# Kernel optimization log

Measured on AMD Instinct MI355X. Metric: run time of the kernel, lower is better.

The kernel has to match this reference:

```python
"""Hybrid interleaved decoder trunk: 4 consecutive layers, causal over all positions.

Layer i uses token mixer (i mod 4): 0 short gated conv, 1 multi-head latent attention,
2 sliding-window GQA with sinks and the shared T5 relative bias, 3 forgetting attention.
Every layer is a macaron block:
  x += 1/2 SwiGLU(rms(x)); x += W_out[mixer(u_mix) | memattn(u_mem)], u = rms(x) @ W_in; x += 1/2 SwiGLU(rms(x))
where one combined input projection per layer feeds the mixer head groups and 4 memory
cross-attention heads, and one output projection merges their concatenated outputs.
Inputs: x (BATCH, SEQ, D_MODEL), mem (BATCH, 256, D_MODEL), plus learned parameters.
Output: (BATCH, SEQ, D_MODEL).
"""
import math
import jax, jax.numpy as jnp
from jax import lax
import numpy as np

D_MODEL = 2048
BATCH = 4
SEQ = 2048
DEPTH = 4

N_MIXERS = 4
N_LAYERS_A = (DEPTH + N_MIXERS - 1) // N_MIXERS
N_LAYERS_B = (DEPTH + N_MIXERS - 2) // N_MIXERS
N_LAYERS_C = (DEPTH + N_MIXERS - 3) // N_MIXERS
N_LAYERS_D = (DEPTH + N_MIXERS - 4) // N_MIXERS

MEM_LEN = 256
D_FF = 5632
RMS_EPS = 1e-6
BLOCK = 128

MEM_HEADS = 4
MEM_HEAD_DIM = 128
MEM_WIDTH = MEM_HEADS * MEM_HEAD_DIM

CONV_WIDTH = D_MODEL
CONV_K = 3
CONV_IN = 3 * CONV_WIDTH

MLA_HEADS = 16
MLA_Q_RANK = 512
MLA_KV_RANK = 512
MLA_NOPE = 128
MLA_ROPE = 64
MLA_V = 128
MLA_QK = MLA_NOPE + MLA_ROPE
MLA_IN = MLA_Q_RANK + MLA_KV_RANK + MLA_ROPE
ROPE_THETA = 10000.0

SWA_Q_HEADS = 32
SWA_KV_HEADS = 4
SWA_HEAD_DIM = 64
WINDOW = 128
SWA_IN = (SWA_Q_HEADS + 2 * SWA_KV_HEADS) * SWA_HEAD_DIM
REL_BUCKETS = 32
REL_MAX_DIST = 128

FOX_HEADS = 32
FOX_HEAD_DIM = 64
FOX_WIDTH = FOX_HEADS * FOX_HEAD_DIM
FOX_IN = 3 * FOX_WIDTH + FOX_HEADS


def rms_norm(x, g):
    xf = x.astype(jnp.float32)
    y = xf * lax.rsqrt(jnp.mean(xf * xf, axis=-1, keepdims=True) + RMS_EPS)
    return (y * g.astype(jnp.float32)).astype(x.dtype)


def swiglu(h, w_gate, w_up, w_down):
    return (jax.nn.silu(h @ w_gate) * (h @ w_up)) @ w_down


def rope(t, pos):
    half = t.shape[-1] // 2
    inv = ROPE_THETA ** (-jnp.arange(half, dtype=jnp.float32) / half)
    ang = pos.astype(jnp.float32)[:, None] * inv
    cos = jnp.cos(ang)[:, None, :]
    sin = jnp.sin(ang)[:, None, :]
    t1 = t[..., :half].astype(jnp.float32)
    t2 = t[..., half:].astype(jnp.float32)
    return jnp.concatenate([t1 * cos - t2 * sin, t1 * sin + t2 * cos], axis=-1).astype(t.dtype)


def t5_causal_bucket(dist):
    exact = REL_BUCKETS // 2
    d = np.maximum(dist, 0)
    log_b = exact + (np.log(np.maximum(d, 1) / exact) / np.log(REL_MAX_DIST / exact)
                     * (REL_BUCKETS - exact)).astype(np.int32)
    log_b = np.minimum(log_b, REL_BUCKETS - 1)
    return np.where(d < exact, d, log_b).astype(np.int32)


def causal_attention_blocks(q, k, v, scale, log_f_cum=None):
    """Dense causal softmax attention swept over 128-query blocks.
    q, k (B, S, H, dq); v (B, S, H, dv); log_f_cum (B, S, H) cumulative log forget gates or None.
    With log_f_cum, logit[t, s] += c[t] - c[s] = sum_{s<j<=t} log f_j."""
    b, s, h, _ = q.shape
    nblk = s // BLOCK
    k_pos = jnp.arange(s)
    c_bhs = None if log_f_cum is None else log_f_cum.astype(jnp.float32).transpose(0, 2, 1)

    def one_block(i):
        start = i * BLOCK
        qb = lax.dynamic_slice_in_dim(q, start, BLOCK, axis=1)
        logits = jnp.einsum('bqhd,bkhd->bhqk', qb, k, preferred_element_type=jnp.float32) * scale
        if c_bhs is not None:
            cq = lax.dynamic_slice_in_dim(c_bhs, start, BLOCK, axis=2)
            logits = logits + (cq[..., :, None] - c_bhs[..., None, :])
        q_pos = start + jnp.arange(BLOCK)
        mask = k_pos[None, :] <= q_pos[:, None]
        logits = jnp.where(mask, logits, -jnp.inf)
        p = jax.nn.softmax(logits, axis=-1).astype(v.dtype)
        return jnp.einsum('bhqk,bkhd->bqhd', p, v)

    out = lax.map(one_block, jnp.arange(nblk))
    return out.swapaxes(0, 1).reshape(b, s, h, v.shape[-1])


def sliding_window_attention(q, k, v, sinks, rel_bias):
    """Banded causal GQA, window WINDOW (<= BLOCK), learned per-head sinks, T5 relative bias.
    q (B, S, Hq, d); k, v (B, S, Hkv, d); sinks (Hq,); rel_bias (REL_BUCKETS, Hq)."""
    b, s, hq, d = q.shape
    hkv = k.shape[2]
    g = hq // hkv
    nblk = s // BLOCK
    qb = q.reshape(b, nblk, BLOCK, hkv, g, d)

    def band(t):
        tb = t.reshape(b, nblk, BLOCK, hkv, d)
        prev = jnp.pad(tb, ((0, 0), (1, 0), (0, 0), (0, 0), (0, 0)))[:, :-1]
        return jnp.concatenate([prev, tb], axis=2)

    kb, vb = band(k), band(v)
    logits = jnp.einsum('bnqhgd,bnkhd->bnhgqk', qb, kb,
                        preferred_element_type=jnp.float32) * (1.0 / math.sqrt(d))
    dist = np.arange(BLOCK)[:, None] + BLOCK - np.arange(2 * BLOCK)[None, :]
    in_window = (dist >= 0) & (dist < WINDOW)
    bias = rel_bias.astype(jnp.float32)[t5_causal_bucket(dist)]
    bias = bias.reshape(BLOCK, 2 * BLOCK, hkv, g).transpose(2, 3, 0, 1)
    key_valid = (np.arange(nblk)[:, None] * BLOCK - BLOCK + np.arange(2 * BLOCK)[None, :]) >= 0
    mask = in_window[None] & key_valid[:, None, :]
    logits = jnp.where(mask[None, :, None, None], logits + bias, -jnp.inf)
    sink = sinks.astype(jnp.float32).reshape(hkv, g)[None, None, :, :, None, None]
    sink = jnp.broadcast_to(sink, logits.shape[:-1] + (1,))
    probs = jax.nn.softmax(jnp.concatenate([logits, sink], axis=-1), axis=-1)[..., :-1]
    out = jnp.einsum('bnhgqk,bnkhd->bnqhgd', probs.astype(v.dtype), vb)
    return out.reshape(b, s, hq, d)


def memory_attention(mq, mk, mv):
    logits = jnp.einsum('bshd,bmhd->bhsm', mq, mk,
                        preferred_element_type=jnp.float32) * (1.0 / math.sqrt(MEM_HEAD_DIM))
    p = jax.nn.softmax(logits, axis=-1).astype(mv.dtype)
    return jnp.einsum('bhsm,bmhd->bshd', p, mv)


def short_conv_mixer(u, conv_w):
    s = u.shape[1]
    gb, gc, xt = jnp.split(u, 3, axis=-1)
    z = gc * xt
    zp = jnp.pad(z, ((0, 0), (CONV_K - 1, 0), (0, 0)))
    conv = zp[:, 0:s] * conv_w[0]
    for tap in range(1, CONV_K):
        conv = conv + zp[:, tap:tap + s] * conv_w[tap]
    return gb * conv


def mla_mixer(u, q_a_norm, w_q_b, kv_a_norm, w_kv_b, q_norm, k_norm):
    b, s, _ = u.shape
    q_lat = u[..., :MLA_Q_RANK]
    kv_lat = u[..., MLA_Q_RANK:MLA_Q_RANK + MLA_KV_RANK]
    k_rope = u[..., MLA_Q_RANK + MLA_KV_RANK:].reshape(b, s, 1, MLA_ROPE)
    q = (rms_norm(q_lat, q_a_norm) @ w_q_b).reshape(b, s, MLA_HEADS, MLA_QK)
    kv = (rms_norm(kv_lat, kv_a_norm) @ w_kv_b).reshape(b, s, MLA_HEADS, MLA_NOPE + MLA_V)
    k_nope, v = kv[..., :MLA_NOPE], kv[..., MLA_NOPE:]
    pos = jnp.arange(s)
    q_nope = rms_norm(q[..., :MLA_NOPE], q_norm[:MLA_NOPE])
    q_rot = rope(rms_norm(q[..., MLA_NOPE:], q_norm[MLA_NOPE:]), pos)
    k_nope = rms_norm(k_nope, k_norm[:MLA_NOPE])
    k_rot = rope(rms_norm(k_rope, k_norm[MLA_NOPE:]), pos)
    k_rot = jnp.broadcast_to(k_rot, (b, s, MLA_HEADS, MLA_ROPE))
    q_full = jnp.concatenate([q_nope, q_rot], axis=-1)
    k_full = jnp.concatenate([k_nope, k_rot], axis=-1)
    out = causal_attention_blocks(q_full, k_full, v, 1.0 / math.sqrt(MLA_QK))
    return out.reshape(b, s, MLA_HEADS * MLA_V)


def swa_mixer(u, q_norm, k_norm, sinks, rel_bias):
    b, s, _ = u.shape
    nq = SWA_Q_HEADS * SWA_HEAD_DIM
    nk = SWA_KV_HEADS * SWA_HEAD_DIM
    q = rms_norm(u[..., :nq].reshape(b, s, SWA_Q_HEADS, SWA_HEAD_DIM), q_norm)
    k = rms_norm(u[..., nq:nq + nk].reshape(b, s, SWA_KV_HEADS, SWA_HEAD_DIM), k_norm)
    v = u[..., nq + nk:].reshape(b, s, SWA_KV_HEADS, SWA_HEAD_DIM)
    out = sliding_window_attention(q, k, v, sinks, rel_bias)
    return out.reshape(b, s, nq)


def fox_mixer(u, b_f, q_norm, k_norm):
    b, s, _ = u.shape
    q = rms_norm(u[..., :FOX_WIDTH].reshape(b, s, FOX_HEADS, FOX_HEAD_DIM), q_norm)
    k = rms_norm(u[..., FOX_WIDTH:2 * FOX_WIDTH].reshape(b, s, FOX_HEADS, FOX_HEAD_DIM), k_norm)
    v = u[..., 2 * FOX_WIDTH:3 * FOX_WIDTH].reshape(b, s, FOX_HEADS, FOX_HEAD_DIM)
    f_logit = u[..., 3 * FOX_WIDTH:].astype(jnp.float32) + b_f.astype(jnp.float32)
    log_f_cum = jnp.cumsum(jax.nn.log_sigmoid(f_logit), axis=1)
    out = causal_attention_blocks(q, k, v, 1.0 / math.sqrt(FOX_HEAD_DIM), log_f_cum)
    return out.reshape(b, s, FOX_WIDTH)


def setup_inputs(seed: int = 0) -> dict:
    key = jax.random.key(seed)
    keys = iter(jax.random.split(key, 64))

    def nrm(shape, fan_in):
        return jax.random.normal(next(keys), shape, jnp.float32) * (fan_in ** -0.5)

    def gain(shape):
        return 1.0 + 0.1 * jax.random.normal(next(keys), shape, jnp.float32)

    d, f = D_MODEL, D_FF
    inp = {}
    inp["x"] = jax.random.normal(next(keys), (BATCH, SEQ, d), jnp.float32)
    inp["mem"] = jax.random.normal(next(keys), (BATCH, MEM_LEN, d), jnp.float32)
    inp["norm_ffn1"] = gain((DEPTH, d))
    inp["ffn1_w_gate"] = nrm((DEPTH, d, f), d)
    inp["ffn1_w_up"] = nrm((DEPTH, d, f), d)
    inp["ffn1_w_down"] = nrm((DEPTH, f, d), f)
    inp["norm_mix"] = gain((DEPTH, d))
    inp["norm_ffn2"] = gain((DEPTH, d))
    inp["ffn2_w_gate"] = nrm((DEPTH, d, f), d)
    inp["ffn2_w_up"] = nrm((DEPTH, d, f), d)
    inp["ffn2_w_down"] = nrm((DEPTH, f, d), f)
    inp["norm_mem"] = gain((DEPTH, d))
    inp["mem_w_kv"] = nrm((DEPTH, d, 2 * MEM_WIDTH), d)
    inp["mem_q_norm"] = gain((DEPTH, MEM_HEAD_DIM))
    inp["mem_k_norm"] = gain((DEPTH, MEM_HEAD_DIM))
    inp["conv_w_in"] = nrm((N_LAYERS_A, d, CONV_IN + MEM_WIDTH), d)
    inp["conv_w"] = nrm((N_LAYERS_A, CONV_K, CONV_WIDTH), CONV_K)
    inp["conv_w_out"] = nrm((N_LAYERS_A, CONV_WIDTH + MEM_WIDTH, d), CONV_WIDTH + MEM_WIDTH)
    inp["mla_w_in"] = nrm((N_LAYERS_B, d, MLA_IN + MEM_WIDTH), d)
    inp["mla_q_a_norm"] = gain((N_LAYERS_B, MLA_Q_RANK))
    inp["mla_w_q_b"] = nrm((N_LAYERS_B, MLA_Q_RANK, MLA_HEADS * MLA_QK), MLA_Q_RANK)
    inp["mla_kv_a_norm"] = gain((N_LAYERS_B, MLA_KV_RANK))
    inp["mla_w_kv_b"] = nrm((N_LAYERS_B, MLA_KV_RANK, MLA_HEADS * (MLA_NOPE + MLA_V)), MLA_KV_RANK)
    inp["mla_q_norm"] = gain((N_LAYERS_B, MLA_QK))
    inp["mla_k_norm"] = gain((N_LAYERS_B, MLA_QK))
    inp["mla_w_out"] = nrm((N_LAYERS_B, MLA_HEADS * MLA_V + MEM_WIDTH, d), MLA_HEADS * MLA_V + MEM_WIDTH)
    inp["swa_w_in"] = nrm((N_LAYERS_C, d, SWA_IN + MEM_WIDTH), d)
    inp["swa_q_norm"] = gain((N_LAYERS_C, SWA_HEAD_DIM))
    inp["swa_k_norm"] = gain((N_LAYERS_C, SWA_HEAD_DIM))
    inp["swa_sinks"] = 0.5 * jax.random.normal(next(keys), (N_LAYERS_C, SWA_Q_HEADS), jnp.float32)
    swa_out_in = SWA_Q_HEADS * SWA_HEAD_DIM + MEM_WIDTH
    inp["swa_w_out"] = nrm((N_LAYERS_C, swa_out_in, d), swa_out_in)
    inp["rel_bias"] = 0.5 * jax.random.normal(next(keys), (REL_BUCKETS, SWA_Q_HEADS), jnp.float32)
    inp["fox_w_in"] = nrm((N_LAYERS_D, d, FOX_IN + MEM_WIDTH), d)
    inp["fox_b_f"] = jax.random.uniform(next(keys), (N_LAYERS_D, FOX_HEADS), jnp.float32, 1.0, 4.0)
    inp["fox_q_norm"] = gain((N_LAYERS_D, FOX_HEAD_DIM))
    inp["fox_k_norm"] = gain((N_LAYERS_D, FOX_HEAD_DIM))
    inp["fox_w_out"] = nrm((N_LAYERS_D, FOX_WIDTH + MEM_WIDTH, d), FOX_WIDTH + MEM_WIDTH)
    return inp


def reference(x, mem, norm_ffn1, ffn1_w_gate, ffn1_w_up, ffn1_w_down, norm_mix,
              norm_ffn2, ffn2_w_gate, ffn2_w_up, ffn2_w_down,
              norm_mem, mem_w_kv, mem_q_norm, mem_k_norm,
              conv_w_in, conv_w, conv_w_out,
              mla_w_in, mla_q_a_norm, mla_w_q_b, mla_kv_a_norm, mla_w_kv_b, mla_q_norm, mla_k_norm, mla_w_out,
              swa_w_in, swa_q_norm, swa_k_norm, swa_sinks, swa_w_out, rel_bias,
              fox_w_in, fox_b_f, fox_q_norm, fox_k_norm, fox_w_out):
    b, s, _ = x.shape
    m_len = mem.shape[1]
    for i in range(DEPTH):
        kind, occ = i % N_MIXERS, i // N_MIXERS
        x = x + 0.5 * swiglu(rms_norm(x, norm_ffn1[i]), ffn1_w_gate[i], ffn1_w_up[i], ffn1_w_down[i])
        h = rms_norm(x, norm_mix[i])
        if kind == 0:
            u = h @ conv_w_in[occ]
            mix = short_conv_mixer(u[..., :-MEM_WIDTH], conv_w[occ])
            w_out = conv_w_out[occ]
        elif kind == 1:
            u = h @ mla_w_in[occ]
            mix = mla_mixer(u[..., :-MEM_WIDTH], mla_q_a_norm[occ], mla_w_q_b[occ], mla_kv_a_norm[occ],
                            mla_w_kv_b[occ], mla_q_norm[occ], mla_k_norm[occ])
            w_out = mla_w_out[occ]
        elif kind == 2:
            u = h @ swa_w_in[occ]
            mix = swa_mixer(u[..., :-MEM_WIDTH], swa_q_norm[occ], swa_k_norm[occ], swa_sinks[occ], rel_bias)
            w_out = swa_w_out[occ]
        else:
            u = h @ fox_w_in[occ]
            mix = fox_mixer(u[..., :-MEM_WIDTH], fox_b_f[occ], fox_q_norm[occ], fox_k_norm[occ])
            w_out = fox_w_out[occ]
        mkv = (rms_norm(mem, norm_mem[i]) @ mem_w_kv[i]).reshape(b, m_len, 2, MEM_HEADS, MEM_HEAD_DIM)
        mk = rms_norm(mkv[:, :, 0], mem_k_norm[i])
        mv = mkv[:, :, 1]
        mq = rms_norm(u[..., -MEM_WIDTH:].reshape(b, s, MEM_HEADS, MEM_HEAD_DIM), mem_q_norm[i])
        mem_out = memory_attention(mq, mk, mv).reshape(b, s, MEM_WIDTH)
        x = x + jnp.concatenate([mix, mem_out], axis=-1) @ w_out
        x = x + 0.5 * swiglu(rms_norm(x, norm_ffn2[i]), ffn2_w_gate[i], ffn2_w_up[i], ffn2_w_down[i])
    return x
```

## Files before the change

### kernel.hip

```cpp
#include <hip/hip_runtime.h>
#include <cstdio>
#include <cstdint>

#ifndef MK_ONE_LAUNCH
#define MK_ONE_LAUNCH 1
#endif

#define LAS __attribute__((address_space(3)))
typedef unsigned short bf16_t;
typedef short bf16x8 __attribute__((ext_vector_type(8)));
typedef float f32x4 __attribute__((ext_vector_type(4)));
typedef float f32x16 __attribute__((ext_vector_type(16)));
typedef unsigned u32x4 __attribute__((ext_vector_type(4)));
typedef unsigned u32x2 __attribute__((ext_vector_type(2)));

constexpr int D_MODEL = 2048, BATCH = 4, SEQ = 2048, MTOK = BATCH * SEQ, D_FF = 5632, MEM_LEN = 256, MMEM = BATCH * MEM_LEN;
constexpr int N_GU = 2 * D_FF;
constexpr int NIN0 = 6656, NIN1 = 1792, NIN2 = 3072, NIN3 = 6912;
constexpr int K_OUT = 2560;
constexpr float RMS_EPS = 1e-6f;
constexpr float LOG2E = 1.4426950408889634f;

constexpr size_t MiB = 1u << 20;
constexpr size_t WS_CTL = 0, CTL_ZERO_BYTES = 1 * MiB;
constexpr size_t WS_PSUM = 1 * MiB, WS_UPS = 2 * MiB, WS_PSMEM = 3 * MiB, WS_CB = 4 * MiB;
constexpr size_t WS_XB = 8 * MiB, WS_MEMB = 40 * MiB, WS_MKV = 44 * MiB, WS_MK = 52 * MiB, WS_MVT = 56 * MiB;
constexpr size_t WS_CAT = 60 * MiB, WS_HID = 100 * MiB, WS_U = 188 * MiB, WS_QM = 296 * MiB, WS_KVM = 344 * MiB;
constexpr size_t WS_KBUF = 408 * MiB, WS_VTBUF = 456 * MiB;
constexpr size_t WS_WGU = 488 * MiB;
constexpr size_t WS_WD = 840 * MiB;
constexpr size_t WS_WIN0 = 1016 * MiB, WS_WIN1 = 1042 * MiB, WS_WIN2 = 1049 * MiB, WS_WIN3 = 1061 * MiB;
constexpr size_t WS_WOUT = 1088 * MiB;
constexpr size_t WS_WQB = 1128 * MiB, WS_WKVB = 1131 * MiB, WS_WMKV = 1135 * MiB, WS_END = 1151 * MiB;
constexpr size_t WGU_BYTES = (size_t)N_GU * D_MODEL * 2, WD_BYTES = (size_t)D_MODEL * D_FF * 2, WOUT_BYTES = (size_t)D_MODEL * K_OUT * 2;
static_assert(WGU_BYTES == 44 * MiB && WD_BYTES == 22 * MiB && WOUT_BYTES == 10 * MiB, "weight sizes");

enum { I_X = 0, I_MEM, I_NORM_FFN1, I_F1G, I_F1U, I_F1D, I_NORM_MIX, I_NORM_FFN2, I_F2G, I_F2U, I_F2D, I_NORM_MEM, I_MEM_WKV, I_MEM_QN, I_MEM_KN,
       I_CONV_WIN, I_CONV_W, I_CONV_WOUT, I_MLA_WIN, I_MLA_QAN, I_MLA_WQB, I_MLA_KVAN, I_MLA_WKVB, I_MLA_QN, I_MLA_KN, I_MLA_WOUT,
       I_SWA_WIN, I_SWA_QN, I_SWA_KN, I_SWA_SINKS, I_SWA_WOUT, I_REL_BIAS, I_FOX_WIN, I_FOX_BF, I_FOX_QN, I_FOX_KN, I_FOX_WOUT, N_INPUTS };

__device__ __forceinline__ unsigned pk2(float lo, float hi) {
    typedef __bf16 b2 __attribute__((ext_vector_type(2))); typedef float f2 __attribute__((ext_vector_type(2)));
    return __builtin_bit_cast(unsigned, __builtin_convertvector((f2){lo, hi}, b2)); }
__device__ __forceinline__ float bf_lo(unsigned w) { return __uint_as_float(w << 16); }
__device__ __forceinline__ float bf_hi(unsigned w) { return __uint_as_float(w & 0xffff0000u); }
__device__ __forceinline__ void unpack8(const u32x4 v, float (&f)[8]) {
    f[0] = bf_lo(v.x); f[1] = bf_hi(v.x); f[2] = bf_lo(v.y); f[3] = bf_hi(v.y); f[4] = bf_lo(v.z); f[5] = bf_hi(v.z); f[6] = bf_lo(v.w); f[7] = bf_hi(v.w); }
__device__ __forceinline__ u32x4 pack8(const float (&f)[8]) { u32x4 o; o.x = pk2(f[0], f[1]); o.y = pk2(f[2], f[3]); o.z = pk2(f[4], f[5]); o.w = pk2(f[6], f[7]); return o; }
#define GAS __attribute__((address_space(1)))
__device__ __forceinline__ const GAS char* uni_ptr(const char* p) {
    const unsigned long long v = (unsigned long long)p; const unsigned lo = __builtin_amdgcn_readfirstlane((unsigned)v), hi = __builtin_amdgcn_readfirstlane((unsigned)(v >> 32));
    return (const GAS char*)(((unsigned long long)hi << 32) | lo); }
__device__ __forceinline__ float rope_invf_turns(int i) {
    return __builtin_amdgcn_exp2f(-(float)i * (13.287712379549449f / 32.0f)) * 0.15915494309189535f; }
__device__ __forceinline__ void rope_cs(int pos, int i, float& c, float& s) {
    float t = (float)pos * rope_invf_turns(i); t = t - floorf(t); c = __builtin_amdgcn_cosf(t); s = __builtin_amdgcn_sinf(t); }

namespace pg8 {
constexpr int BM = 256, BK = 64, HALF = 128, HTB = HALF * BK * 2, STAGE_BYTES = 8 * HTB, NXCD = 8, WGM = 8;
__host__ __device__ __forceinline__ int lds_byte(int r, int c) { const int st = (r >> 4) * 2 + (c >> 5), rr = r & 15, cc = c & 31, ob = rr * 64 + cc * 2; return st * 1024 + (ob ^ (((ob >> 9) & 1) << 5)); }
__host__ __device__ __forceinline__ void stage_rc(int b, int& R, int& C) { const int st = b / 1024, sb = b % 1024, swz = sb ^ (((sb >> 9) & 1) << 5); R = (st >> 1) * 16 + swz / 64; C = (st & 1) * 32 + (swz % 64) / 2; }
__host__ __device__ __forceinline__ int perm32(int rho) { const int n = rho >> 4, i = rho & 15; return 8 * (i >> 2) + 4 * n + (i & 3); }
struct Unit { int pm, pn; };
struct Gemm { const bf16_t* A; const bf16_t* Bt; int M, N, K, lda; };
struct StaticOrder {
    int nM, nN, nwg, G, c;
    __host__ __device__ void init(int M, int N, int G_, int c_) { nM = M / BM; nN = N / BM; nwg = nM * nN; G = G_; c = c_; }
    __host__ __device__ bool next(int i, Unit& u) const {
        const long L = (long)i * G + c; if (L >= nwg) return false;
        int wgid = (int)L; { const int q = nwg / NXCD, r = nwg % NXCD, xcd = wgid % NXCD, off = wgid / NXCD; wgid = (xcd < r ? xcd * (q + 1) : r * (q + 1) + (xcd - r) * q) + off; }
        const int nig = WGM * nN, gid = wgid / nig, fm = gid * WGM, gsz = (nM - fm) < WGM ? (nM - fm) : WGM;
        u.pm = fm + ((wgid % nig) % gsz); u.pn = (wgid % nig) / gsz; return true;
    }
    __device__ __forceinline__ void a_ready(const Unit&) const {}
    __device__ __forceinline__ void done(const Unit&) const {}
};

template <int CNT>
__device__ __forceinline__ void rows_rstd(const float* ps, int pitch, int off, int row0, int fq, float inv_dim, float (&rs)[2][4]) {
    float t[2][4];
#pragma unroll
    for (int ai = 0; ai < 2; ++ai)
#pragma unroll
        for (int m = 0; m < 4; ++m) { const float* p = ps + (size_t)(row0 + ai * HALF + m * 16) * pitch + off + fq * (CNT / 4); float s = 0.f;
#pragma unroll
            for (int i = 0; i < CNT / 4; ++i) s += p[i];
            t[ai][m] = s; }
#pragma unroll
    for (int ai = 0; ai < 2; ++ai)
#pragma unroll
        for (int m = 0; m < 4; ++m) { float s = t[ai][m]; s += __shfl_xor(s, 16); s += __shfl_xor(s, 32); rs[ai][m] = 1.0f / sqrtf(s * inv_dim + RMS_EPS); }
}
__device__ __forceinline__ float silu_mul(float g, float u) { return g * __builtin_amdgcn_rcpf(1.0f + __builtin_amdgcn_exp2f(-g * LOG2E)) * u; }

struct EpiSwiGLU {
    static constexpr bool PERM = true, AFTER_DRAIN = false;
    bf16_t* H; const float* ps;
    __device__ __forceinline__ void operator()(const f32x4 (&acc)[2][2][4][2], const Unit& u, int wr, int wc, int fr, int fq) const {
        const int row0 = u.pm * BM + wr * 64 + fr, col0 = u.pn * 128 + wc * 32 + 8 * fq;
        float rs[2][4]; rows_rstd<32>(ps, 32, 0, row0, fq, 1.0f / D_MODEL, rs);
#pragma unroll
        for (int ai = 0; ai < 2; ++ai)
#pragma unroll
            for (int m = 0; m < 4; ++m) {
                const int row = row0 + ai * HALF + m * 16;
                const float r = rs[ai][m];
                const f32x4 g0 = acc[ai][0][m][0] * r, g1 = acc[ai][0][m][1] * r, u0 = acc[ai][1][m][0] * r, u1 = acc[ai][1][m][1] * r;
                u32x4 w;
                w.x = pk2(silu_mul(g0[0], u0[0]), silu_mul(g0[1], u0[1])); w.y = pk2(silu_mul(g0[2], u0[2]), silu_mul(g0[3], u0[3]));
                w.z = pk2(silu_mul(g1[0], u1[0]), silu_mul(g1[1], u1[1])); w.w = pk2(silu_mul(g1[2], u1[2]), silu_mul(g1[3], u1[3]));
                *(u32x4*)(H + (size_t)row * D_FF + col0) = w;
            }
    }
};
struct EpiResid {
    static constexpr bool PERM = false, AFTER_DRAIN = false;
    const float* base; float* out; bf16_t* xb; float* ps; float alpha;
    __device__ __forceinline__ void operator()(const f32x4 (&acc)[2][2][4][2], const Unit& u, int wr, int wc, int fr, int fq) const {
        const int row0 = u.pm * BM + wr * 64 + fr, col0 = u.pn * BM + wc * 32 + 4 * fq;
#pragma unroll
        for (int ai = 0; ai < 2; ++ai) {
            f32x4 bv[4][2][2];
#pragma unroll
            for (int m = 0; m < 4; ++m)
#pragma unroll
                for (int bj = 0; bj < 2; ++bj)
#pragma unroll
                    for (int n = 0; n < 2; ++n) bv[m][bj][n] = *(const f32x4*)(base + (size_t)(row0 + ai * HALF + m * 16) * D_MODEL + col0 + bj * HALF + n * 16);
#pragma unroll
            for (int m = 0; m < 4; ++m) {
                const int row = row0 + ai * HALF + m * 16; const size_t off = (size_t)row * D_MODEL + col0;
                float ss = 0.f;
#pragma unroll
                for (int bj = 0; bj < 2; ++bj)
#pragma unroll
                    for (int n = 0; n < 2; ++n) {
                        const f32x4 v = bv[m][bj][n] + acc[ai][bj][m][n] * alpha;
                        *(f32x4*)(out + off + bj * HALF + n * 16) = v;
                        u32x2 w; w.x = pk2(v[0], v[1]); w.y = pk2(v[2], v[3]);
                        *(u32x2*)(xb + off + bj * HALF + n * 16) = w;
                        ss += (v[0] * v[0] + v[1] * v[1]) + (v[2] * v[2] + v[3] * v[3]);
                    }
                ss += __shfl_xor(ss, 16); ss += __shfl_xor(ss, 32);
                if (fq == 0) ps[(size_t)row * 32 + u.pn * 4 + wc] = ss;
            }
        }
    }
};
template <int CNT, bool WPS> struct EpiScale {
    static constexpr bool PERM = true, AFTER_DRAIN = false;
    bf16_t* O; int ldo; const float* ps; int ps_pitch, ps_off; float inv_dim; float* ops;
    __device__ __forceinline__ void operator()(const f32x4 (&acc)[2][2][4][2], const Unit& u, int wr, int wc, int fr, int fq) const {
        const int row0 = u.pm * BM + wr * 64 + fr, col0 = u.pn * BM + wc * 32 + 8 * fq;
        float rs[2][4]; rows_rstd<CNT>(ps, ps_pitch, ps_off, row0, fq, inv_dim, rs);
#pragma unroll
        for (int ai = 0; ai < 2; ++ai)
#pragma unroll
            for (int m = 0; m < 4; ++m) {
                const int row = row0 + ai * HALF + m * 16;
                const float r = rs[ai][m];
                float ss = 0.f;
#pragma unroll
                for (int bj = 0; bj < 2; ++bj) {
                    const f32x4 v0 = acc[ai][bj][m][0] * r, v1 = acc[ai][bj][m][1] * r;
                    if (WPS) ss += (v0[0] * v0[0] + v0[1] * v0[1]) + (v0[2] * v0[2] + v0[3] * v0[3]) + (v1[0] * v1[0] + v1[1] * v1[1]) + (v1[2] * v1[2] + v1[3] * v1[3]);
                    u32x4 w; w.x = pk2(v0[0], v0[1]); w.y = pk2(v0[2], v0[3]); w.z = pk2(v1[0], v1[1]); w.w = pk2(v1[2], v1[3]);
                    *(u32x4*)(O + (size_t)row * ldo + col0 + bj * HALF) = w;
                }
                if (WPS) { ss += __shfl_xor(ss, 16); ss += __shfl_xor(ss, 32); if (fq == 0) ops[(size_t)row * 32 + u.pn * 4 + wc] = ss; }
            }
    }
};

template <class Epi, class Sched, bool ALIGN_EPI = true>
__device__ __forceinline__ void gemm_phase(LAS unsigned char* lds, const Gemm g, const Sched& S, const Epi& E) {
    const int tid = threadIdx.x, wid = __builtin_amdgcn_readfirstlane(tid >> 6), lane = tid & 63, wr = wid >> 2, wc = wid & 3, fr = lane & 15, fq = lane >> 4;
    const int K = g.K, nt = K / BK, lda = g.lda;
    unsigned voffA[2], voffB[2];
#pragma unroll
    for (int i = 0; i < 2; ++i) { int R, C; stage_rc(tid * 16 + i * 8192, R, C); const int Rb = Epi::PERM ? ((R & ~31) + perm32(R & 31)) : R;
        voffA[i] = (unsigned)(R * lda + C) * 2u; voffB[i] = (unsigned)(Rb * K + C) * 2u; }
    const size_t kstep = (size_t)(BK * 2);
    const size_t hstepA = (size_t)HALF * lda * 2, hstepB = (size_t)HALF * K * 2;
    const size_t tstepA = 2 * hstepA, tstepB = 2 * hstepB;
    const unsigned ldsw = (unsigned)wid * 1024u;
    const int aoff = lds_byte(wr * 64 + fr, fq * 8), boff = lds_byte(wc * 32 + fr, fq * 8);
#define PG8_SA(b, h) (((b) * 2 + (h)) * HTB)
#define PG8_SB(b, h) ((4 + (b) * 2 + (h)) * HTB)
#define PG8_STAGE(bufoff, gbase, voff) do { _Pragma("unroll") for (int _i = 0; _i < 2; ++_i) \
        __builtin_amdgcn_global_load_lds((const unsigned*)((const char*)(gbase) + (voff)[_i]), (LAS unsigned*)(lds + (bufoff) + ldsw + _i * 8192), 16, 0, 0); } while (0)
#define PG8_LDA(dst, b, h) do { _Pragma("unroll") for (int m = 0; m < 4; ++m) _Pragma("unroll") for (int k = 0; k < 2; ++k) dst[m][k] = *(const LAS bf16x8*)(lds + PG8_SA(b, h) + aoff + m * 2048 + k * 1024); } while (0)
#define PG8_LDB(dst, b, h) do { _Pragma("unroll") for (int n = 0; n < 2; ++n) _Pragma("unroll") for (int k = 0; k < 2; ++k) dst[n][k] = *(const LAS bf16x8*)(lds + PG8_SB(b, h) + boff + n * 2048 + k * 1024); } while (0)
#define PG8_MMA(ai, bj, At, Bt) do { __builtin_amdgcn_s_setprio(1); _Pragma("unroll") for (int m = 0; m < 4; ++m) _Pragma("unroll") for (int n = 0; n < 2; ++n) _Pragma("unroll") for (int k = 0; k < 2; ++k) \
        acc[ai][bj][m][n] = __builtin_amdgcn_mfma_f32_16x16x32_bf16(Bt[n][k], At[m][k], acc[ai][bj][m][n], 0, 0, 0); __builtin_amdgcn_s_setprio(0); } while (0)
#define PG8_WAIT_V(n) asm volatile("s_waitcnt vmcnt(" #n ")" ::: "memory")
#define PG8_WAIT_L(n) asm volatile("s_waitcnt lgkmcnt(" #n ")" ::: "memory")
#define PG8_BAR __builtin_amdgcn_s_barrier()
#define PG8_SCHED __builtin_amdgcn_sched_barrier(0)
    Unit cur, nxt; int ui = 0;
    if (!S.next(0, cur)) return;
    f32x4 acc[2][2][4][2];
#pragma unroll
    for (int a = 0; a < 2; ++a)
#pragma unroll
        for (int b = 0; b < 2; ++b)
#pragma unroll
            for (int m = 0; m < 4; ++m)
#pragma unroll
                for (int n = 0; n < 2; ++n) acc[a][b][m][n] = (f32x4){0.f, 0.f, 0.f, 0.f};
    bf16x8 At[4][2], B0[2][2], B1[2][2];
    const char* cA = (const char*)g.A + (size_t)cur.pm * tstepA; const char* cB = (const char*)g.Bt + (size_t)cur.pn * tstepB;
    S.a_ready(cur);
    PG8_STAGE(PG8_SB(0, 0), cB, voffB); PG8_STAGE(PG8_SB(0, 1), cB + hstepB, voffB); PG8_STAGE(PG8_SA(0, 0), cA, voffA); PG8_STAGE(PG8_SA(0, 1), cA + hstepA, voffA);
    if (wr == 1) PG8_BAR;
    PG8_WAIT_V(2); PG8_BAR;
    PG8_STAGE(PG8_SB(1, 0), cB + kstep, voffB); PG8_STAGE(PG8_SA(1, 0), cA + kstep, voffA); PG8_STAGE(PG8_SB(1, 1), cB + hstepB + kstep, voffB);
    PG8_WAIT_V(6); PG8_BAR;
    for (;;) {
        const bool has_next = S.next(ui + 1, nxt);
        const char* nA = has_next ? (const char*)g.A + (size_t)nxt.pm * tstepA : cA; const char* nB = has_next ? (const char*)g.Bt + (size_t)nxt.pn * tstepB : cB;
        for (int t = 0; t < nt; t += 2) {
            const bool last = (t == nt - 2);
            const char* a1 = cA + (size_t)(t + 1) * kstep;
            const char* a2 = last ? nA : cA + (size_t)(t + 2) * kstep; const char* b2 = last ? nB : cB + (size_t)(t + 2) * kstep;
            const char* a3 = a2 + kstep; const char* b3 = b2 + kstep;
            if (last && has_next) S.a_ready(nxt);
            PG8_LDB(B0, 0, 0); PG8_LDB(B1, 0, 1); PG8_SCHED; PG8_LDA(At, 0, 0); PG8_STAGE(PG8_SA(1, 1), a1 + hstepA, voffA);
            PG8_WAIT_V(8); PG8_WAIT_L(0); PG8_BAR; PG8_MMA(0, 0, At, B0); PG8_MMA(0, 1, At, B1); PG8_BAR; PG8_SCHED;
            PG8_LDA(At, 0, 1); PG8_STAGE(PG8_SB(0, 0), b2, voffB); PG8_STAGE(PG8_SB(0, 1), b2 + hstepB, voffB); PG8_STAGE(PG8_SA(0, 0), a2, voffA);
            PG8_WAIT_V(8); PG8_WAIT_L(0); PG8_BAR; PG8_MMA(1, 0, At, B0); PG8_MMA(1, 1, At, B1); PG8_BAR; PG8_SCHED;
            PG8_LDB(B0, 1, 0); PG8_LDB(B1, 1, 1); PG8_SCHED; PG8_LDA(At, 1, 0); PG8_STAGE(PG8_SA(0, 1), a2 + hstepA, voffA);
            PG8_WAIT_V(8); PG8_WAIT_L(0); PG8_BAR; PG8_MMA(0, 0, At, B0); PG8_MMA(0, 1, At, B1); PG8_BAR; PG8_SCHED;
            PG8_LDA(At, 1, 1); PG8_STAGE(PG8_SB(1, 0), b3, voffB); PG8_STAGE(PG8_SB(1, 1), b3 + hstepB, voffB); PG8_STAGE(PG8_SA(1, 0), a3, voffA);
            PG8_WAIT_V(8); PG8_WAIT_L(0); PG8_BAR; PG8_MMA(1, 0, At, B0); PG8_MMA(1, 1, At, B1); PG8_BAR; PG8_SCHED;
        }
        if constexpr (ALIGN_EPI) { if (wr == 0) PG8_BAR; }
        E(acc, cur, wr, wc, fr, fq); S.done(cur);
        if (!has_next) break;
#pragma unroll
        for (int a = 0; a < 2; ++a)
#pragma unroll
            for (int b = 0; b < 2; ++b)
#pragma unroll
                for (int m = 0; m < 4; ++m)
#pragma unroll
                    for (int n = 0; n < 2; ++n) acc[a][b][m][n] = (f32x4){0.f, 0.f, 0.f, 0.f};
        cur = nxt; cA = nA; cB = nB; ++ui;
        if constexpr (ALIGN_EPI) { if (wr == 1) PG8_BAR; }
    }
    PG8_WAIT_V(0);
    if constexpr (!ALIGN_EPI) { if (wr == 0) PG8_BAR; }
    PG8_BAR;
#undef PG8_SA
#undef PG8_SB
#undef PG8_STAGE
#undef PG8_LDA
#undef PG8_LDB
#undef PG8_MMA
#undef PG8_WAIT_V
#undef PG8_WAIT_L
#undef PG8_BAR
#undef PG8_SCHED
}
}

struct FaArgs {
    const bf16_t* Q; int q_pitch, q_col0, q_hstride;
    const bf16_t* K; const bf16_t* Vt; int Skv, kv_group, nheads;
    bf16_t* O; int o_pitch, o_col0;
    const float* qgain; const float* bias; const float* sinks; float qscale;
};
__device__ const unsigned char T5_BUCKET[128] = {
    0, 1, 2, 3, 4, 5, 6, 7, 8, 9, 10, 11, 12, 13, 14, 15, 16, 16, 16, 17, 17, 18, 18, 18, 19, 19, 19, 20, 20, 20, 20, 21, 21, 21, 21, 22, 22, 22, 22, 22, 23, 23, 23, 23, 23, 23,
    24, 24, 24, 24, 24, 24, 25, 25, 25, 25, 25, 25, 25, 26, 26, 26, 26, 26, 26, 26, 26, 27, 27, 27, 27, 27, 27, 27, 27, 27, 27, 28, 28, 28, 28, 28, 28, 28, 28, 28, 28,
    29, 29, 29, 29, 29, 29, 29, 29, 29, 29, 29, 29, 30, 30, 30, 30, 30, 30, 30, 30, 30, 30, 30, 30, 30, 30, 31, 31, 31, 31, 31, 31, 31, 31, 31, 31, 31, 31, 31, 31, 31};

template <int DQK, int DV, int MODE>
__device__ __forceinline__ void fa_unit(LAS unsigned char* lds, const FaArgs& A, const int b, const int h, const int qb) {
    constexpr int NKS = DQK / 16, NDB = DV / 32, KP = DQK + 8, VP = 68;
    constexpr int KBYTES = 64 * KP * 2, VBYTES = DV * VP * 2;
    constexpr int OFF_K = 0, OFF_V = 2 * KBYTES, OFF_B = OFF_V + 2 * VBYTES, OFF_TAB = OFF_B + 512;
    static_assert(OFF_TAB + 512 <= 131072, "FA LDS");
    constexpr int KCH = DQK / 8, KPT = 64 * KCH / 512, VPT = DV * 8 / 512;
    static_assert(KPT * 512 == 64 * KCH && VPT * 512 == DV * 8, "FA staging");
    const int tid = threadIdx.x, lane = tid & 63, w = __builtin_amdgcn_readfirstlane(tid >> 6), r = lane & 31, hh = lane >> 5;
    const int q0 = qb * 256, qw0 = q0 + w * 32, qpos = qw0 + r;
    const int bhk = (MODE == 1) ? b * (A.nheads / A.kv_group) + h / A.kv_group : b * A.nheads + h;

    bf16x8 Qf[NKS];
    {
        int opq = 0; asm volatile("" : "+v"(opq));
        const bf16_t* Qp = A.Q + (size_t)(b * SEQ + qpos) * A.q_pitch + A.q_col0 + h * A.q_hstride + 8 * hh;
        float qf[NKS][8];
#pragma unroll
        for (int ks = 0; ks < NKS; ++ks) { const u32x4 v = *(const u32x4*)(Qp + 16 * ks); unpack8(v, qf[ks]); }
        if constexpr (MODE == 0) {
            float sn = 0.f, sr = 0.f;
#pragma unroll
            for (int ks = 0; ks < 8; ++ks)
#pragma unroll
                for (int j = 0; j < 8; ++j) sn += qf[ks][j] * qf[ks][j];
#pragma unroll
            for (int ks = 8; ks < 12; ++ks)
#pragma unroll
                for (int j = 0; j < 8; ++j) sr += qf[ks][j] * qf[ks][j];
            sn += __shfl_xor(sn, 32); sr += __shfl_xor(sr, 32);
            const float rn = 1.0f / sqrtf(sn * (1.0f / 128.0f) + RMS_EPS), rr = 1.0f / sqrtf(sr * (1.0f / 64.0f) + RMS_EPS);
#pragma unroll
            for (int ks = 0; ks < 8; ++ks) {
                const f32x4 g0 = *(const f32x4*)(A.qgain + 16 * ks + 8 * hh), g1 = *(const f32x4*)(A.qgain + 16 * ks + 8 * hh + 4);
#pragma unroll
                for (int j = 0; j < 4; ++j) { qf[ks][j] *= rn * g0[j] * A.qscale; qf[ks][4 + j] *= rn * g1[j] * A.qscale; }
            }
#pragma unroll
            for (int ks = 8; ks < 10; ++ks) {
                const int i0 = 16 * (ks - 8) + 8 * hh;
                const f32x4 ga0 = *(const f32x4*)(A.qgain + 128 + i0), ga1 = *(const f32x4*)(A.qgain + 128 + i0 + 4);
                const f32x4 gb0 = *(const f32x4*)(A.qgain + 160 + i0), gb1 = *(const f32x4*)(A.qgain + 160 + i0 + 4);
#pragma unroll
                for (int j = 0; j < 8; ++j) {
                    const float ga = j < 4 ? ga0[j & 3] : ga1[j & 3], gb = j < 4 ? gb0[j & 3] : gb1[j & 3];
                    const float t1 = qf[ks][j] * rr * ga, t2 = qf[ks + 2][j] * rr * gb;
                    float c, s; rope_cs(qpos, i0 + j + opq, c, s);
                    qf[ks][j] = (t1 * c - t2 * s) * A.qscale; qf[ks + 2][j] = (t1 * s + t2 * c) * A.qscale;
                }
            }
        } else {
            float ss = 0.f;
#pragma unroll
            for (int ks = 0; ks < NKS; ++ks)
#pragma unroll
                for (int j = 0; j < 8; ++j) ss += qf[ks][j] * qf[ks][j];
            ss += __shfl_xor(ss, 32);
            const float rs = 1.0f / sqrtf(ss * (1.0f / DQK) + RMS_EPS) * A.qscale;
#pragma unroll
            for (int ks = 0; ks < NKS; ++ks) {
                const f32x4 g0 = *(const f32x4*)(A.qgain + 16 * ks + 8 * hh), g1 = *(const f32x4*)(A.qgain + 16 * ks + 8 * hh + 4);
#pragma unroll
                for (int j = 0; j < 4; ++j) { qf[ks][j] *= rs * g0[j]; qf[ks][4 + j] *= rs * g1[j]; }
            }
        }
#pragma unroll
        for (int ks = 0; ks < NKS; ++ks) Qf[ks] = __builtin_bit_cast(bf16x8, pack8(qf[ks]));
    }
    if constexpr (MODE == 1) { if (tid < 128) *(LAS float*)(lds + OFF_TAB + 4 * tid) = A.bias[(int)T5_BUCKET[tid] * 32 + h] * LOG2E; }

    int t_lo = 0, t_hi;
    if constexpr (MODE == 3) t_hi = A.Skv / 64; else t_hi = 4 * qb + 4;
    if constexpr (MODE == 1) { const int lowk = q0 - 127; t_lo = lowk > 0 ? lowk / 64 : 0; }
    const int nt = t_hi - t_lo;
    const bf16_t* Kg = A.K + (size_t)bhk * A.Skv * DQK;
    const bf16_t* Vg = A.Vt + (size_t)bhk * DV * A.Skv;
    const float* Bg = (MODE == 2) ? A.bias + (size_t)(b * A.nheads + h) * SEQ : nullptr;
    u32x4 kst[KPT], vst[VPT]; f32x4 bst = (f32x4){0.f, 0.f, 0.f, 0.f};
    unsigned koff[KPT], voff[VPT];
#pragma unroll
    for (int i = 0; i < KPT; ++i) { const int c = tid + 512 * i, row = c / KCH, cc = c % KCH; koff[i] = (unsigned)(row * DQK + cc * 8) * 2u; }
#pragma unroll
    for (int i = 0; i < VPT; ++i) { const int c = tid + 512 * i, d = c >> 3, cc = c & 7; voff[i] = (unsigned)(d * A.Skv + cc * 8) * 2u; }
#define FA_LOAD(t) do { const GAS char* _kt = uni_ptr((const char*)Kg + (size_t)(64 * (t)) * DQK * 2); const GAS char* _vt = uni_ptr((const char*)Vg + (size_t)(64 * (t)) * 2); \
        _Pragma("unroll") for (int _i = 0; _i < KPT; ++_i) kst[_i] = *(const GAS u32x4*)(_kt + koff[_i]); \
        _Pragma("unroll") for (int _i = 0; _i < VPT; ++_i) vst[_i] = *(const GAS u32x4*)(_vt + voff[_i]); \
        if (MODE == 2) { if (tid < 16) bst = *(const f32x4*)(Bg + 64 * (t) + 4 * tid); } } while (0)
#define FA_WRITE(buf) do { \
        _Pragma("unroll") for (int _i = 0; _i < KPT; ++_i) { const int _c = tid + 512 * _i, _row = _c / KCH, _cc = _c % KCH; *(LAS u32x4*)(lds + OFF_K + (buf) * KBYTES + (_row * KP + _cc * 8) * 2) = kst[_i]; } \
        _Pragma("unroll") for (int _i = 0; _i < VPT; ++_i) { const int _c = tid + 512 * _i, _d = _c >> 3, _cc = _c & 7; LAS unsigned char* _p = lds + OFF_V + (buf) * VBYTES + (_d * VP + _cc * 8) * 2; \
            *(LAS u32x2*)_p = (u32x2){vst[_i].x, vst[_i].y}; *(LAS u32x2*)(_p + 8) = (u32x2){vst[_i].z, vst[_i].w}; } \
        if (MODE == 2) { if (tid < 16) *(LAS f32x4*)(lds + OFF_B + (buf) * 256 + 16 * tid) = bst; } } while (0)

    f32x16 O[NDB];
#pragma unroll
    for (int db = 0; db < NDB; ++db)
#pragma unroll
        for (int i = 0; i < 16; ++i) O[db][i] = 0.f;
    float m_run = -1e30f, l_run = 0.f;
    FA_LOAD(t_lo);
    for (int it = 0; it < nt; ++it) {
        const int t = t_lo + it, buf = it & 1;
        FA_WRITE(buf);
        __syncthreads();
        if (it + 1 < nt) FA_LOAD(t + 1);
#pragma unroll
        for (int sub = 0; sub < 2; ++sub) {
            const int ks0 = 64 * t + 32 * sub;
            bool active = true;
            if constexpr (MODE == 0 || MODE == 2) active = (ks0 <= qw0 + 31);
            if constexpr (MODE == 1) active = (ks0 <= qw0 + 31) && (ks0 + 31 >= qw0 - 127);
            if (!active) continue;
            f32x16 s;
            if constexpr (MODE == 2) {
#pragma unroll
                for (int g = 0; g < 4; ++g) { const f32x4 bb = *(const LAS f32x4*)(lds + OFF_B + buf * 256 + (32 * sub + 8 * g + 4 * hh) * 4); s[4 * g] = bb[0]; s[4 * g + 1] = bb[1]; s[4 * g + 2] = bb[2]; s[4 * g + 3] = bb[3]; }
            } else if constexpr (MODE == 1) {
#pragma unroll
                for (int i = 0; i < 16; ++i) { int dist = qpos - (ks0 + (i & 3) + 8 * (i >> 2) + 4 * hh); dist = dist < 0 ? 0 : (dist > 127 ? 127 : dist); s[i] = *(const LAS float*)(lds + OFF_TAB + 4 * dist); }
            } else {
#pragma unroll
                for (int i = 0; i < 16; ++i) s[i] = 0.f;
            }
#pragma unroll
            for (int ks = 0; ks < NKS; ++ks) {
                const bf16x8 a = *(const LAS bf16x8*)(lds + OFF_K + buf * KBYTES + ((32 * sub + r) * KP + 16 * ks + 8 * hh) * 2);
                s = __builtin_amdgcn_mfma_f32_32x32x16_bf16(a, Qf[ks], s, 0, 0, 0);
            }
            if constexpr (MODE == 0 || MODE == 2) {
                if (ks0 + 31 > qw0) {
#pragma unroll
                    for (int i = 0; i < 16; ++i) { const int key = ks0 + (i & 3) + 8 * (i >> 2) + 4 * hh; if (key > qpos) s[i] = -__builtin_inff(); }
                }
            }
            if constexpr (MODE == 1) {
#pragma unroll
                for (int i = 0; i < 16; ++i) { const int key = ks0 + (i & 3) + 8 * (i >> 2) + 4 * hh; if ((unsigned)(qpos - key) >= 128u) s[i] = -__builtin_inff(); }
            }
            float mx = s[0];
#pragma unroll
            for (int i = 1; i < 16; ++i) mx = fmaxf(mx, s[i]);
            mx = fmaxf(mx, __shfl_xor(mx, 32));
            const float mnew = fmaxf(m_run, mx);
            const float alpha = __builtin_amdgcn_exp2f(m_run - mnew);
            m_run = mnew;
            float psum = 0.f;
#pragma unroll
            for (int i = 0; i < 16; ++i) { s[i] = __builtin_amdgcn_exp2f(s[i] - mnew); psum += s[i]; }
            l_run = l_run * alpha + psum;
#pragma unroll
            for (int db = 0; db < NDB; ++db)
#pragma unroll
                for (int i = 0; i < 16; ++i) O[db][i] *= alpha;
            bf16x8 P[2];
#pragma unroll
            for (int s2 = 0; s2 < 2; ++s2) { u32x4 pw; pw.x = pk2(s[8 * s2], s[8 * s2 + 1]); pw.y = pk2(s[8 * s2 + 2], s[8 * s2 + 3]); pw.z = pk2(s[8 * s2 + 4], s[8 * s2 + 5]); pw.w = pk2(s[8 * s2 + 6], s[8 * s2 + 7]); P[s2] = __builtin_bit_cast(bf16x8, pw); }
#pragma unroll
            for (int db = 0; db < NDB; ++db)
#pragma unroll
                for (int s2 = 0; s2 < 2; ++s2) {
                    const LAS unsigned char* vp = lds + OFF_V + buf * VBYTES + ((32 * db + r) * VP + 32 * sub + 16 * s2 + 4 * hh) * 2;
                    const u32x2 lo = *(const LAS u32x2*)vp, hi = *(const LAS u32x2*)(vp + 16);
                    const bf16x8 a = __builtin_bit_cast(bf16x8, (u32x4){lo.x, lo.y, hi.x, hi.y});
                    O[db] = __builtin_amdgcn_mfma_f32_32x32x16_bf16(a, P[s2], O[db], 0, 0, 0);
                }
        }
    }
#undef FA_LOAD
#undef FA_WRITE
    float l_tot = l_run + __shfl_xor(l_run, 32);
    if constexpr (MODE == 1) l_tot += __builtin_amdgcn_exp2f(A.sinks[h] * LOG2E - m_run);
    const float inv_l = 1.0f / l_tot;
    bf16_t* Op = A.O + (size_t)(b * SEQ + qpos) * A.o_pitch + A.o_col0 + h * DV;
#pragma unroll
    for (int db = 0; db < NDB; ++db)
#pragma unroll
        for (int g = 0; g < 4; ++g) {
            u32x2 wv; wv.x = pk2(O[db][4 * g] * inv_l, O[db][4 * g + 1] * inv_l); wv.y = pk2(O[db][4 * g + 2] * inv_l, O[db][4 * g + 3] * inv_l);
            *(u32x2*)(Op + 32 * db + 8 * g + 4 * hh) = wv;
        }
    __syncthreads();
}

template <int D>
__device__ __forceinline__ void headnorm_items(const bf16_t* src, int src_pitch, int src_col0, int src_hstride, int H, const float* gain,
                                               bf16_t* dst, int dst_D, int dst_d0, int S, int M, int gw, int NGW, int lane) {
    constexpr int LPI = D / 8, IPW = 64 / LPI;
    const int li = lane % LPI, sub = lane / LPI;
    const f32x4 g0 = *(const f32x4*)(gain + 8 * li), g1 = *(const f32x4*)(gain + 8 * li + 4);
    const int total = M * H;
    for (int it = gw * IPW + sub; it < total; it += NGW * IPW) {
        const int m = it / H, h = it % H;
        const u32x4 v = *(const u32x4*)(src + (size_t)m * src_pitch + src_col0 + h * src_hstride + 8 * li);
        float f[8]; unpack8(v, f);
        float ss = 0.f;
#pragma unroll
        for (int j = 0; j < 8; ++j) ss += f[j] * f[j];
#pragma unroll
        for (int o = 1; o < LPI; o <<= 1) ss += __shfl_xor(ss, o);
        const float rs = 1.0f / sqrtf(ss * (1.0f / D) + RMS_EPS);
#pragma unroll
        for (int j = 0; j < 4; ++j) { f[j] *= rs * g0[j]; f[4 + j] *= rs * g1[j]; }
        const int bb = m / S, s = m % S;
        *(u32x4*)(dst + ((size_t)(bb * H + h) * S + s) * dst_D + dst_d0 + 8 * li) = pack8(f);
    }
}
__device__ __forceinline__ void mla_krope_items(const bf16_t* src, int src_pitch, int col0, const float* gain, bf16_t* Kd, int gw, int NGW, int lane) {
    const int li = lane & 7, sub = lane >> 3;
    const f32x4 ga = *(const f32x4*)(gain + 4 * li), gb = *(const f32x4*)(gain + 32 + 4 * li);
    for (int m = gw * 8 + sub; m < MTOK; m += NGW * 8) {
        const u32x2 va = *(const u32x2*)(src + (size_t)m * src_pitch + col0 + 4 * li), vb = *(const u32x2*)(src + (size_t)m * src_pitch + col0 + 32 + 4 * li);
        float a[4] = {bf_lo(va.x), bf_hi(va.x), bf_lo(va.y), bf_hi(va.y)}, bq[4] = {bf_lo(vb.x), bf_hi(vb.x), bf_lo(vb.y), bf_hi(vb.y)};
        float ss = 0.f;
#pragma unroll
        for (int j = 0; j < 4; ++j) ss += a[j] * a[j] + bq[j] * bq[j];
        ss += __shfl_xor(ss, 1); ss += __shfl_xor(ss, 2); ss += __shfl_xor(ss, 4);
        const float rs = 1.0f / sqrtf(ss * (1.0f / 64.0f) + RMS_EPS);
        const int bb = m / SEQ, s = m % SEQ;
        float o1[4], o2[4];
#pragma unroll
        for (int j = 0; j < 4; ++j) { const float t1 = a[j] * rs * ga[j], t2 = bq[j] * rs * gb[j]; float c, sn; rope_cs(s, 4 * li + j, c, sn); o1[j] = t1 * c - t2 * sn; o2[j] = t1 * sn + t2 * c; }
        const u32x2 w1 = (u32x2){pk2(o1[0], o1[1]), pk2(o1[2], o1[3])}, w2 = (u32x2){pk2(o2[0], o2[1]), pk2(o2[2], o2[3])};
#pragma unroll
        for (int h = 0; h < 16; ++h) { bf16_t* kp = Kd + ((size_t)(bb * 16 + h) * SEQ + s) * 192 + 128; *(u32x2*)(kp + 4 * li) = w1; *(u32x2*)(kp + 32 + 4 * li) = w2; }
    }
}
__device__ __forceinline__ void vtrans_items(const bf16_t* src, int pitch, int col0, int hstride, int H, int DV, bf16_t* dst, int S, int B, LAS unsigned char* scr, int gw, int NGW, int lane) {
    const int ndb = DV / 32, ntb = S / 64, total = B * H * ntb * ndb;
    for (int it = gw; it < total; it += NGW) {
        const int dbk = it % ndb, tb = (it / ndb) % ntb, bh = it / (ndb * ntb), bb = bh / H, h = bh % H;
        u32x4 v[4];
#pragma unroll
        for (int i = 0; i < 4; ++i) { const int c = lane + 64 * i, tok = c >> 2, dc = c & 3; v[i] = *(const u32x4*)(src + (size_t)(bb * S + 64 * tb + tok) * pitch + col0 + h * hstride + 32 * dbk + 8 * dc); }
#pragma unroll
        for (int i = 0; i < 4; ++i) { const int c = lane + 64 * i, tok = c >> 2, dc = c & 3; const unsigned wv[4] = {v[i].x, v[i].y, v[i].z, v[i].w};
#pragma unroll
            for (int e = 0; e < 8; ++e) *(LAS unsigned short*)(scr + ((8 * dc + e) * 66 + tok) * 2) = (unsigned short)((e & 1) ? (wv[e >> 1] >> 16) : (wv[e >> 1] & 0xffffu)); }
        asm volatile("s_waitcnt lgkmcnt(0)" ::: "memory");
        const int d = lane & 31, half = lane >> 5;
        unsigned o[16];
#pragma unroll
        for (int i = 0; i < 16; ++i) o[i] = *(const LAS unsigned*)(scr + (d * 66 + 32 * half + 2 * i) * 2);
        bf16_t* dp = dst + ((size_t)(bh * DV + 32 * dbk + d)) * S + 64 * tb + 32 * half;
#pragma unroll
        for (int i = 0; i < 4; ++i) *(u32x4*)(dp + 8 * i) = (u32x4){o[4 * i], o[4 * i + 1], o[4 * i + 2], o[4 * i + 3]};
        asm volatile("s_waitcnt lgkmcnt(0)" ::: "memory");
    }
}
__device__ __forceinline__ void conv_items(const bf16_t* u, const float* cw, bf16_t* cat, int gt, int NT) {
    const int total = MTOK * (D_MODEL / 8);
    for (int it = gt; it < total; it += NT) {
        const int m = it / (D_MODEL / 8), c8 = (it % (D_MODEL / 8)) * 8, s = m % SEQ;
        float z[3][8];
#pragma unroll
        for (int tap = 0; tap < 3; ++tap) {
            const int back = 2 - tap;
            if (s - back >= 0) { const bf16_t* p = u + (size_t)(m - back) * NIN0 + c8; float gc[8], xt[8]; unpack8(*(const u32x4*)(p + D_MODEL), gc); unpack8(*(const u32x4*)(p + 2 * D_MODEL), xt);
#pragma unroll
                for (int j = 0; j < 8; ++j) z[tap][j] = gc[j] * xt[j]; }
            else {
#pragma unroll
                for (int j = 0; j < 8; ++j) z[tap][j] = 0.f; }
        }
        float gb[8], o[8]; unpack8(*(const u32x4*)(u + (size_t)m * NIN0 + c8), gb);
#pragma unroll
        for (int j = 0; j < 8; ++j) o[j] = gb[j] * (z[0][j] * cw[c8 + j] + z[1][j] * cw[D_MODEL + c8 + j] + z[2][j] * cw[2 * D_MODEL + c8 + j]);
        *(u32x4*)(cat + (size_t)m * K_OUT + c8) = pack8(o);
    }
}
__device__ __forceinline__ void fox_scan_items(const bf16_t* u, int pitch, int fcol0, const float* bfv, float* CB, int gw, int NGW, int lane) {
    for (int it = gw; it < BATCH * 32; it += NGW) {
        const int bb = it / 32, h = it % 32; const float bias = bfv[h];
        float v[32]; float run = 0.f;
#pragma unroll
        for (int i = 0; i < 32; ++i) { const int s = lane * 32 + i; const float x = __uint_as_float(((unsigned)u[(size_t)(bb * SEQ + s) * pitch + fcol0 + h]) << 16) + bias;
            const float ls = fminf(x, 0.f) - log1pf(expf(-fabsf(x))); run += ls; v[i] = run; }
        float tot = run;
#pragma unroll
        for (int o = 1; o < 64; o <<= 1) { const float t = __shfl_up(tot, o); if (lane >= o) tot += t; }
        const float base = tot - run;
        float* cp = CB + (size_t)it * SEQ + lane * 32;
#pragma unroll
        for (int i = 0; i < 8; ++i) *(f32x4*)(cp + 4 * i) = (f32x4){-(base + v[4 * i]) * LOG2E, -(base + v[4 * i + 1]) * LOG2E, -(base + v[4 * i + 2]) * LOG2E, -(base + v[4 * i + 3]) * LOG2E};
    }
}
__device__ __forceinline__ void rowinit_items(const float* src, bf16_t* dst, float* ps, int rows, int gw, int NGW, int lane) {
    for (int m = gw; m < rows; m += NGW) {
        const f32x4* xr = (const f32x4*)(src + (size_t)m * D_MODEL); float ss = 0.f;
#pragma unroll
        for (int j = 0; j < 8; ++j) { const f32x4 v = xr[64 * j + lane]; ss += (v[0] * v[0] + v[1] * v[1]) + (v[2] * v[2] + v[3] * v[3]);
            *(u32x2*)(dst + (size_t)m * D_MODEL + 4 * (64 * j + lane)) = (u32x2){pk2(v[0], v[1]), pk2(v[2], v[3])}; }
#pragma unroll
        for (int o = 1; o < 64; o <<= 1) ss += __shfl_xor(ss, o);
        if (lane < 32) ps[(size_t)m * 32 + lane] = (lane == 0) ? ss : 0.f;
    }
}

struct Seg { int in_idx; int src_off; int K; int Nsrc; int col0; int ncols; int dst_mib; int dst_boff; int drow0; int gain_idx; int gain_off; int inter; };
#define SEG_FFN(L) \
    {I_F1G, (L) * D_MODEL * D_FF, D_MODEL, D_FF, 0, D_FF, 488 + 44 * (2 * (L)), 0, 0, I_NORM_FFN1, (L) * D_MODEL, 1}, \
    {I_F1U, (L) * D_MODEL * D_FF, D_MODEL, D_FF, 0, D_FF, 488 + 44 * (2 * (L)), 0, 128, I_NORM_FFN1, (L) * D_MODEL, 1}, \
    {I_F1D, (L) * D_MODEL * D_FF, D_FF, D_MODEL, 0, D_MODEL, 840 + 22 * (2 * (L)), 0, 0, -1, 0, 0}, \
    {I_F2G, (L) * D_MODEL * D_FF, D_MODEL, D_FF, 0, D_FF, 488 + 44 * (2 * (L) + 1), 0, 0, I_NORM_FFN2, (L) * D_MODEL, 1}, \
    {I_F2U, (L) * D_MODEL * D_FF, D_MODEL, D_FF, 0, D_FF, 488 + 44 * (2 * (L) + 1), 0, 128, I_NORM_FFN2, (L) * D_MODEL, 1}, \
    {I_F2D, (L) * D_MODEL * D_FF, D_FF, D_MODEL, 0, D_MODEL, 840 + 22 * (2 * (L) + 1), 0, 0, -1, 0, 0}, \
    {I_MEM_WKV, (L) * D_MODEL * 1024, D_MODEL, 1024, 0, 1024, 1135, 0, (L) * 1024, I_NORM_MEM, (L) * D_MODEL, 0}
__device__ const Seg SEGS[] = {
    SEG_FFN(0), SEG_FFN(1), SEG_FFN(2), SEG_FFN(3),
    {I_CONV_WIN, 0, D_MODEL, 6656, 0, 6656, 1016, 0, 0, I_NORM_MIX, 0 * D_MODEL, 0},
    {I_CONV_WOUT, 0, K_OUT, D_MODEL, 0, D_MODEL, 1088, 0, 0, -1, 0, 0},
    {I_MLA_WIN, 0, D_MODEL, 1600, 0, 1024, 1042, 0, 0, I_NORM_MIX, 1 * D_MODEL, 0},
    {I_MLA_WIN, 0, D_MODEL, 1600, 1088, 512, 1042, 0, 1024, I_NORM_MIX, 1 * D_MODEL, 0},
    {I_MLA_WIN, 0, D_MODEL, 1600, 1024, 64, 1042, 0, 1536, I_NORM_MIX, 1 * D_MODEL, 0},
    {I_MLA_WQB, 0, 512, 3072, 0, 3072, 1128, 0, 0, I_MLA_QAN, 0, 0},
    {I_MLA_WKVB, 0, 512, 4096, 0, 4096, 1131, 0, 0, I_MLA_KVAN, 0, 0},
    {I_MLA_WOUT, 0, K_OUT, D_MODEL, 0, D_MODEL, 1098, 0, 0, -1, 0, 0},
    {I_SWA_WIN, 0, D_MODEL, 3072, 0, 3072, 1049, 0, 0, I_NORM_MIX, 2 * D_MODEL, 0},
    {I_SWA_WOUT, 0, K_OUT, D_MODEL, 0, D_MODEL, 1108, 0, 0, -1, 0, 0},
    {I_FOX_WIN, 0, D_MODEL, 6688, 0, 6144, 1061, 0, 0, I_NORM_MIX, 3 * D_MODEL, 0},
    {I_FOX_WIN, 0, D_MODEL, 6688, 6176, 512, 1061, 0, 6144, I_NORM_MIX, 3 * D_MODEL, 0},
    {I_FOX_WIN, 0, D_MODEL, 6688, 6144, 32, 1061, 0, 6656, I_NORM_MIX, 3 * D_MODEL, 0},
    {I_FOX_WOUT, 0, K_OUT, D_MODEL, 0, D_MODEL, 1118, 0, 0, -1, 0, 0},
};
constexpr int NSEG = sizeof(SEGS) / sizeof(Seg);

__device__ __forceinline__ void p0_item(const float* W, int K, int Nsrc, int n0src, bf16_t* WT, int drow, const float* gain, LAS float* scr, int k0, int lane) {
    float v[32];
#pragma unroll
    for (int i = 0; i < 32; ++i) { const int kk = 2 * i + (lane >> 5); v[i] = W[(size_t)(k0 + kk) * Nsrc + n0src + (lane & 31)]; }
#pragma unroll
    for (int i = 0; i < 32; ++i) { const int kk = 2 * i + (lane >> 5); scr[kk * 33 + (lane & 31)] = v[i]; }
    asm volatile("s_waitcnt lgkmcnt(0)" ::: "memory");
    const int c = lane & 7;
    f32x4 g0 = (f32x4){1.f, 1.f, 1.f, 1.f}, g1 = g0;
    if (gain) { g0 = *(const f32x4*)(gain + k0 + 8 * c); g1 = *(const f32x4*)(gain + k0 + 8 * c + 4); }
#pragma unroll
    for (int j = 0; j < 4; ++j) { const int n = (lane >> 3) + 8 * j; const LAS float* s = scr + (8 * c) * 33 + n;
        u32x4 o; o.x = pk2(s[0 * 33] * g0[0], s[1 * 33] * g0[1]); o.y = pk2(s[2 * 33] * g0[2], s[3 * 33] * g0[3]); o.z = pk2(s[4 * 33] * g1[0], s[5 * 33] * g1[1]); o.w = pk2(s[6 * 33] * g1[2], s[7 * 33] * g1[3]);
        *(u32x4*)(WT + (size_t)(drow + n) * K + k0 + 8 * c) = o; }
    asm volatile("s_waitcnt lgkmcnt(0)" ::: "memory");
}

#define XB_TMO      128
#define XB_XCNT(j)  (256  + 64 * (j))
#define XB_XSUB(j)  (1280 + 64 * (j))
#define XB_XGEN(j)  (2304 + 64 * (j))
#define XB_TOP      3328
#define XB_TOPGEN   3392
#define XCD_BAR_WORDS 3456
#define XB_SPIN_CAP (1u << 18)
__device__ __forceinline__ unsigned xb_ld(unsigned* p)              { return __hip_atomic_load(p, __ATOMIC_RELAXED, __HIP_MEMORY_SCOPE_AGENT); }
__device__ __forceinline__ unsigned xb_add(unsigned* p, unsigned v) { return __hip_atomic_fetch_add(p, v, __ATOMIC_RELAXED, __HIP_MEMORY_SCOPE_AGENT); }
__device__ __forceinline__ unsigned xb_xcc_id() { return (unsigned)__builtin_amdgcn_s_getreg((3 << 11) | 20) & 0xFu; }
#define XB_SPIN(cond, bar) do { unsigned _sp = 0; while (cond) { __builtin_amdgcn_s_sleep(1); \
    if ((++_sp & 255u) == 0u) { if (xb_ld(&(bar)[XB_TMO])) break; if (_sp > XB_SPIN_CAP) { atomicAdd(&(bar)[XB_TMO], 1u); break; } } } } while (0)
struct XcdBarrier { unsigned* bar; unsigned x; volatile LAS unsigned* st; };
__device__ __forceinline__ XcdBarrier xcd_barrier_post(unsigned* bar, volatile LAS unsigned* st) {
    XcdBarrier b; b.bar = bar; b.x = xb_xcc_id(); b.st = st;
    if (threadIdx.x == 0) (void)xb_add(&bar[XB_XCNT(b.x)], 1u);
    return b;
}
__device__ __forceinline__ void xcd_barrier_complete(unsigned* bar, unsigned x, unsigned& nloc, unsigned& nx) {
    const unsigned G = gridDim.x * gridDim.y * gridDim.z;
    unsigned sum, cnt, mine, sp = 0u;
    for (;;) {
        sum = 0u; cnt = 0u; mine = 0u;
#pragma unroll
        for (unsigned j = 0; j < 16; ++j) { const unsigned c = xb_ld(&bar[XB_XCNT(j)]); sum += c; cnt += (c > 0u) ? 1u : 0u; mine = (j == x) ? c : mine; }
        if (sum == G) break;
        __builtin_amdgcn_s_sleep(1);
        if ((++sp & 255u) == 0u) { if (xb_ld(&bar[XB_TMO])) break; if (sp > XB_SPIN_CAP) { atomicAdd(&bar[XB_TMO], 1u); break; } }
    }
    nloc = mine > 0u ? mine : 1u; nx = cnt > 0u ? cnt : 1u;
}
__device__ __forceinline__ void xcd_barrier(const XcdBarrier& b) {
    asm volatile("s_waitcnt vmcnt(0)" ::: "memory");
    __syncthreads();
    if (threadIdx.x == 0) {
        unsigned* bar = b.bar;
        __builtin_amdgcn_s_waitcnt(0);
        unsigned nloc = b.st[0], nx = b.st[1];
        if (nloc == 0u) { xcd_barrier_complete(bar, b.x, nloc, nx); b.st[0] = nloc; b.st[1] = nx; }
        const unsigned old = xb_add(&bar[XB_XSUB(b.x)], 1u);
        const unsigned gen = old / nloc;
        if (old + 1u == (gen + 1u) * nloc) {
            __builtin_amdgcn_fence(__ATOMIC_RELEASE, "agent");
            asm volatile("s_waitcnt vmcnt(0)" ::: "memory");
            const unsigned og = xb_add(&bar[XB_TOP], 1u);
            const unsigned tg = og / nx;
            if (og + 1u == (tg + 1u) * nx) xb_add(&bar[XB_TOPGEN], 1u);
            else XB_SPIN(xb_ld(&bar[XB_TOPGEN]) == tg, bar);
            __builtin_amdgcn_fence(__ATOMIC_ACQUIRE, "agent");
            xb_add(&bar[XB_XGEN(b.x)], 1u);
            asm volatile("s_waitcnt vmcnt(0)" ::: "memory");
        } else {
            XB_SPIN(xb_ld(&bar[XB_XGEN(b.x)]) == gen, bar);
            __builtin_amdgcn_fence(__ATOMIC_ACQUIRE, "agent");
            asm volatile("s_waitcnt vmcnt(0)" ::: "memory");
        }
    }
    __syncthreads();
}

constexpr int RING_BYTES = 131072, LDSCTL_OFF = RING_BYTES, LDS_BYTES = 147456;
constexpr int CW_BAR = 4096;
constexpr int NPHASES = 35;

struct Args { const float* in[N_INPUTS]; float* out; unsigned char* ws; int ph_lo, ph_hi; };
static_assert(sizeof(Args) == N_INPUTS * 8 + 8 + 8 + 8, "Args has no padding");

__global__ void __launch_bounds__(512, 2) trunk_fwd(Args args) {
    extern __shared__ __attribute__((aligned(16))) unsigned char lds_raw[];
    LAS unsigned char* lds = (LAS unsigned char*)lds_raw;
    const int tid = threadIdx.x, wave = __builtin_amdgcn_readfirstlane(tid >> 6);
    const int G = gridDim.x, bx = blockIdx.x;
    const int vcu = (G % 8 == 0) ? (bx % 8) * (G / 8) + bx / 8 : bx;
    const int gw = vcu * 8 + wave, NGW = G * 8, NT = NGW * 64;
#define LANE_ ({ int t_ = threadIdx.x; asm volatile("" : "+v"(t_)); t_ & 63; })
#define GT_ (gw * 64 + LANE_)
    unsigned char* ws = args.ws;
    const int lo = args.ph_lo, hi = args.ph_hi;
    for (int u = tid; u < (LDS_BYTES - LDSCTL_OFF) / 4; u += 512) ((LAS unsigned*)(lds + LDSCTL_OFF))[u] = 0u;
    __syncthreads();
    XcdBarrier bar; bar.bar = (unsigned*)(ws + WS_CTL) + CW_BAR; bar.x = 0; bar.st = nullptr;
    if (hi - lo > 1) bar = xcd_barrier_post((unsigned*)(ws + WS_CTL) + CW_BAR, (volatile LAS unsigned*)(lds + LDSCTL_OFF + 64));

    float* PSUM = (float*)(ws + WS_PSUM); float* UPS = (float*)(ws + WS_UPS); float* PSMEM = (float*)(ws + WS_PSMEM); float* CB = (float*)(ws + WS_CB);
    bf16_t* XB = (bf16_t*)(ws + WS_XB); bf16_t* MEMB = (bf16_t*)(ws + WS_MEMB); bf16_t* MKV = (bf16_t*)(ws + WS_MKV); bf16_t* MK = (bf16_t*)(ws + WS_MK); bf16_t* MVT = (bf16_t*)(ws + WS_MVT);
    bf16_t* CAT = (bf16_t*)(ws + WS_CAT); bf16_t* HID = (bf16_t*)(ws + WS_HID); bf16_t* U = (bf16_t*)(ws + WS_U); bf16_t* QM = (bf16_t*)(ws + WS_QM); bf16_t* KVM = (bf16_t*)(ws + WS_KVM);
    bf16_t* KBUF = (bf16_t*)(ws + WS_KBUF); bf16_t* VTBUF = (bf16_t*)(ws + WS_VTBUF);
    float* OUT = args.out;

    int ph = 0;
#define PH_ON (lo <= ph && ph < hi)
#define PH_END do { if (lo <= ph && ph + 1 < hi) xcd_barrier(bar); ++ph; } while (0)
#define GEMM_PHASE(EPI_T, E_INIT, Aptr, Bptr, M_, N_, K_, LDA_) do { pg8::Gemm g_{(Aptr), (Bptr), (M_), (N_), (K_), (LDA_)}; pg8::StaticOrder S_; S_.init((M_), (N_), G, bx); \
        EPI_T E_ E_INIT; pg8::gemm_phase<EPI_T, pg8::StaticOrder, true>(lds, g_, S_, E_); } while (0)
#define COMMA ,

    if (PH_ON) {
        LAS float* scr = (LAS float*)(lds + wave * 8448);
        int it = gw, base = 0; const int lane_p0 = LANE_;
        for (int sg = 0; sg < NSEG; ++sg) {
            const Seg s = SEGS[sg];
            const int nbc = s.ncols / 32, n_it = (s.K / 64) * nbc;
            const float* W = args.in[s.in_idx] + s.src_off;
            bf16_t* WT = (bf16_t*)(ws + (size_t)s.dst_mib * MiB);
            const float* gain = s.gain_idx >= 0 ? args.in[s.gain_idx] + s.gain_off : nullptr;
            for (; it < base + n_it; it += NGW) {
                const int rr = it - base, kb = rr / nbc, nb = rr % nbc, n = 32 * nb;
                const int drow = s.drow0 + (s.inter ? (((n >> 7) << 8) + (n & 127)) : n);
                p0_item(W, s.K, s.Nsrc, s.col0 + n, WT, drow, gain, scr, 64 * kb, lane_p0);
            }
            base += n_it;
        }
        rowinit_items(args.in[I_X], XB, PSUM, MTOK, gw, NGW, LANE_);
        rowinit_items(args.in[I_MEM], MEMB, PSMEM, MMEM, gw, NGW, LANE_);
        { u32x4* z1 = (u32x4*)(ws + WS_WIN1 + (size_t)1600 * D_MODEL * 2); const int n1 = 192 * D_MODEL * 2 / 16; for (int i = GT_; i < n1; i += NT) z1[i] = (u32x4){0u, 0u, 0u, 0u};
          u32x4* z3 = (u32x4*)(ws + WS_WIN3 + (size_t)6688 * D_MODEL * 2); const int n3 = 224 * D_MODEL * 2 / 16; for (int i = GT_; i < n3; i += NT) z3[i] = (u32x4){0u, 0u, 0u, 0u}; }
    }
    PH_END;
    if (PH_ON) GEMM_PHASE(pg8::EpiScale<32 COMMA false>, {MKV COMMA 4096 COMMA PSMEM COMMA 32 COMMA 0 COMMA 1.0f / D_MODEL COMMA nullptr}, MEMB, (const bf16_t*)(ws + WS_WMKV), MMEM, 4096, D_MODEL, D_MODEL);
    PH_END;
    if (PH_ON) {
        for (int L = 0; L < 4; ++L) {
            headnorm_items<128>(MKV, 4096, L * 1024, 128, 4, args.in[I_MEM_KN] + L * 128, MK + (size_t)L * 16 * 256 * 128, 128, 0, MEM_LEN, MMEM, gw, NGW, LANE_);
            vtrans_items(MKV, 4096, L * 1024 + 512, 128, 4, 128, MVT + (size_t)L * 16 * 128 * 256, MEM_LEN, BATCH, lds + wave * 4352, gw, NGW, LANE_);
        }
    }
    PH_END;

#define FFN_PHASES(L, WHICH, BASEP) \
    if (PH_ON) GEMM_PHASE(pg8::EpiSwiGLU, {HID COMMA PSUM}, XB, (const bf16_t*)(ws + WS_WGU + (size_t)(2 * (L) + (WHICH)) * WGU_BYTES), MTOK, N_GU, D_MODEL, D_MODEL); \
    PH_END; \
    if (PH_ON) GEMM_PHASE(pg8::EpiResid, {(BASEP) COMMA OUT COMMA XB COMMA PSUM COMMA 0.5f}, HID, (const bf16_t*)(ws + WS_WD + (size_t)(2 * (L) + (WHICH)) * WD_BYTES), MTOK, D_MODEL, D_FF, D_FF); \
    PH_END;
#define OUT_PHASE(L) \
    if (PH_ON) GEMM_PHASE(pg8::EpiResid, {OUT COMMA OUT COMMA XB COMMA PSUM COMMA 1.0f}, CAT, (const bf16_t*)(ws + WS_WOUT + (size_t)(L) * WOUT_BYTES), MTOK, D_MODEL, K_OUT, K_OUT); \
    PH_END;
#define MEM_FA(L, UPITCH, MQCOL) do { FaArgs fa_; fa_.Q = U; fa_.q_pitch = (UPITCH); fa_.q_col0 = (MQCOL); fa_.q_hstride = 128; fa_.K = MK + (size_t)(L) * 16 * 256 * 128; fa_.Vt = MVT + (size_t)(L) * 16 * 128 * 256; \
        fa_.Skv = MEM_LEN; fa_.kv_group = 1; fa_.nheads = 4; fa_.O = CAT; fa_.o_pitch = K_OUT; fa_.o_col0 = 2048; fa_.qgain = args.in[I_MEM_QN] + (L) * 128; fa_.bias = nullptr; fa_.sinks = nullptr; \
        fa_.qscale = 0.08838834764831845f * LOG2E; \
        for (int i_ = bx; i_ < 16 * 8; i_ += G) fa_unit<128, 128, 3>(lds, fa_, (i_ >> 3) >> 2, (i_ >> 3) & 3, i_ & 7); } while (0)

    FFN_PHASES(0, 0, args.in[I_X])
    if (PH_ON) GEMM_PHASE(pg8::EpiScale<32 COMMA false>, {U COMMA NIN0 COMMA PSUM COMMA 32 COMMA 0 COMMA 1.0f / D_MODEL COMMA nullptr}, XB, (const bf16_t*)(ws + WS_WIN0), MTOK, NIN0, D_MODEL, D_MODEL);
    PH_END;
    if (PH_ON) { conv_items(U, args.in[I_CONV_W], CAT, GT_, NT); MEM_FA(0, NIN0, 6144); }
    PH_END;
    OUT_PHASE(0)
    FFN_PHASES(0, 1, OUT)

    FFN_PHASES(1, 0, OUT)
    if (PH_ON) GEMM_PHASE(pg8::EpiScale<32 COMMA true>, {U COMMA NIN1 COMMA PSUM COMMA 32 COMMA 0 COMMA 1.0f / D_MODEL COMMA UPS}, XB, (const bf16_t*)(ws + WS_WIN1), MTOK, NIN1, D_MODEL, D_MODEL);
    PH_END;
    if (PH_ON) {
        GEMM_PHASE(pg8::EpiScale<8 COMMA false>, {QM COMMA 3072 COMMA UPS COMMA 32 COMMA 0 COMMA 1.0f / 512.0f COMMA nullptr}, U, (const bf16_t*)(ws + WS_WQB), MTOK, 3072, 512, NIN1);
        GEMM_PHASE(pg8::EpiScale<8 COMMA false>, {KVM COMMA 4096 COMMA UPS COMMA 32 COMMA 8 COMMA 1.0f / 512.0f COMMA nullptr}, U + 512, (const bf16_t*)(ws + WS_WKVB), MTOK, 4096, 512, NIN1);
    }
    PH_END;
    if (PH_ON) {
        headnorm_items<128>(KVM, 4096, 0, 256, 16, args.in[I_MLA_KN], KBUF, 192, 0, SEQ, MTOK, gw, NGW, LANE_);
        mla_krope_items(U, NIN1, 1536, args.in[I_MLA_KN] + 128, KBUF, gw, NGW, LANE_);
        vtrans_items(KVM, 4096, 128, 256, 16, 128, VTBUF, SEQ, BATCH, lds + wave * 4352, gw, NGW, LANE_);
    }
    PH_END;
    if (PH_ON) {
        FaArgs fa; fa.Q = QM; fa.q_pitch = 3072; fa.q_col0 = 0; fa.q_hstride = 192; fa.K = KBUF; fa.Vt = VTBUF; fa.Skv = SEQ; fa.kv_group = 1; fa.nheads = 16;
        fa.O = CAT; fa.o_pitch = K_OUT; fa.o_col0 = 0; fa.qgain = args.in[I_MLA_QN]; fa.bias = nullptr; fa.sinks = nullptr; fa.qscale = 0.07216878364870323f * LOG2E;
        for (int j = bx; j < 64 * 4; j += G) { const int bh = j >> 2, q4 = j & 3; for (int k = 0; k < 2; ++k) fa_unit<192, 128, 0>(lds, fa, bh >> 4, bh & 15, k ? q4 : 7 - q4); }
        MEM_FA(1, NIN1, 1024);
    }
    PH_END;
    OUT_PHASE(1)
    FFN_PHASES(1, 1, OUT)

    FFN_PHASES(2, 0, OUT)
    if (PH_ON) GEMM_PHASE(pg8::EpiScale<32 COMMA false>, {U COMMA NIN2 COMMA PSUM COMMA 32 COMMA 0 COMMA 1.0f / D_MODEL COMMA nullptr}, XB, (const bf16_t*)(ws + WS_WIN2), MTOK, NIN2, D_MODEL, D_MODEL);
    PH_END;
    if (PH_ON) {
        headnorm_items<64>(U, NIN2, 2048, 64, 4, args.in[I_SWA_KN], KBUF, 64, 0, SEQ, MTOK, gw, NGW, LANE_);
        vtrans_items(U, NIN2, 2304, 64, 4, 64, VTBUF, SEQ, BATCH, lds + wave * 4352, gw, NGW, LANE_);
    }
    PH_END;
    if (PH_ON) {
        FaArgs fa; fa.Q = U; fa.q_pitch = NIN2; fa.q_col0 = 0; fa.q_hstride = 64; fa.K = KBUF; fa.Vt = VTBUF; fa.Skv = SEQ; fa.kv_group = 8; fa.nheads = 32;
        fa.O = CAT; fa.o_pitch = K_OUT; fa.o_col0 = 0; fa.qgain = args.in[I_SWA_QN]; fa.bias = args.in[I_REL_BIAS]; fa.sinks = args.in[I_SWA_SINKS]; fa.qscale = 0.125f * LOG2E;
        for (int i = bx; i < 128 * 8; i += G) { const int bh = i >> 3; fa_unit<64, 64, 1>(lds, fa, bh >> 5, bh & 31, i & 7); }
        MEM_FA(2, NIN2, 2560);
    }
    PH_END;
    OUT_PHASE(2)
    FFN_PHASES(2, 1, OUT)

    FFN_PHASES(3, 0, OUT)
    if (PH_ON) GEMM_PHASE(pg8::EpiScale<32 COMMA false>, {U COMMA NIN3 COMMA PSUM COMMA 32 COMMA 0 COMMA 1.0f / D_MODEL COMMA nullptr}, XB, (const bf16_t*)(ws + WS_WIN3), MTOK, NIN3, D_MODEL, D_MODEL);
    PH_END;
    if (PH_ON) {
        headnorm_items<64>(U, NIN3, 2048, 64, 32, args.in[I_FOX_KN], KBUF, 64, 0, SEQ, MTOK, gw, NGW, LANE_);
        vtrans_items(U, NIN3, 4096, 64, 32, 64, VTBUF, SEQ, BATCH, lds + wave * 4352, gw, NGW, LANE_);
        fox_scan_items(U, NIN3, 6656, args.in[I_FOX_BF], CB, gw, NGW, LANE_);
    }
    PH_END;
    if (PH_ON) {
        FaArgs fa; fa.Q = U; fa.q_pitch = NIN3; fa.q_col0 = 0; fa.q_hstride = 64; fa.K = KBUF; fa.Vt = VTBUF; fa.Skv = SEQ; fa.kv_group = 1; fa.nheads = 32;
        fa.O = CAT; fa.o_pitch = K_OUT; fa.o_col0 = 0; fa.qgain = args.in[I_FOX_QN]; fa.bias = CB; fa.sinks = nullptr; fa.qscale = 0.125f * LOG2E;
        for (int j = bx; j < 128 * 4; j += G) { const int bh = j >> 2, q4 = j & 3; for (int k = 0; k < 2; ++k) fa_unit<64, 64, 2>(lds, fa, bh >> 5, bh & 31, k ? q4 : 7 - q4); }
        MEM_FA(3, NIN3, 6144);
    }
    PH_END;
    OUT_PHASE(3)
    FFN_PHASES(3, 1, OUT)
}

extern "C" void kernel_launch(void* const* d_in, const int* in_sizes, int n_in, void* d_out, int out_size, void* d_ws, size_t ws_size, hipStream_t stream) {
    static int grid = 0;
    if (grid == 0) {
        if (n_in != N_INPUTS || out_size != MTOK * D_MODEL || ws_size < WS_END) { fprintf(stderr, "kernel_launch: unexpected problem: n_in %d out %d ws %zu (need %zu)\n", n_in, out_size, ws_size, (size_t)WS_END); grid = -1; return; }
        int dev = 0, cus = 0, per_cu = 0;
        if (hipGetDevice(&dev) != hipSuccess || hipDeviceGetAttribute(&cus, hipDeviceAttributeMultiprocessorCount, dev) != hipSuccess) { grid = -1; return; }
        if (hipFuncSetAttribute((const void*)trunk_fwd, hipFuncAttributeMaxDynamicSharedMemorySize, LDS_BYTES) != hipSuccess) { fprintf(stderr, "kernel_launch: hipFuncSetAttribute failed\n"); grid = -1; return; }
        if (hipOccupancyMaxActiveBlocksPerMultiprocessor(&per_cu, (const void*)trunk_fwd, 512, LDS_BYTES) != hipSuccess || per_cu < 1)
            fprintf(stderr, "kernel_launch: note: occupancy query reports %d workgroups per CU\n", per_cu);
        (void)hipGetLastError();
        grid = cus;
    }
    if (grid < 0) return;
    if (hipMemsetAsync((char*)d_ws + WS_CTL, 0, CTL_ZERO_BYTES, stream) != hipSuccess) { fprintf(stderr, "kernel_launch: memset failed\n"); return; }
    Args a{};
    for (int i = 0; i < N_INPUTS; ++i) a.in[i] = (const float*)d_in[i];
    a.out = (float*)d_out; a.ws = (unsigned char*)d_ws;
#if MK_ONE_LAUNCH
    a.ph_lo = 0; a.ph_hi = NPHASES;
    hipLaunchKernelGGL(trunk_fwd, dim3(grid), dim3(512), LDS_BYTES, stream, a);
#else
    for (int p = 0; p < NPHASES; ++p) { a.ph_lo = p; a.ph_hi = p + 1; hipLaunchKernelGGL(trunk_fwd, dim3(grid), dim3(512), LDS_BYTES, stream, a); }
#endif
    const hipError_t le = hipPeekAtLastError();
    if (le != hipSuccess) fprintf(stderr, "kernel_launch: launch failed: %s\n", hipGetErrorName(le));
}
```

Before: 6.267 ms.

## Spread fp32-to-bf16 weight conversion into idle tail blocks of later GEMM phases

Phase 0 previously converted every weight matrix to bf16 before any compute could start. Now it converts only the weights the first phases need. The remaining conversion ranges are handed to blocks that sit idle during the tail of later GEMM phases, each assigned through a static slot table that assumes a 256-block grid. The memory KV projection GEMM is folded into the first SwiGLU phase and its headnorm/vtrans work into the layer-0 input projection phase, which removes two barriers. This adds a hard-coded schedule that only applies when the grid is exactly 256, and it carries a risk of lengthening phases if the tail-block assumptions are wrong.

```diff
diff --git a/kernel.hip b/kernel.hip
--- a/kernel.hip
+++ b/kernel.hip
@@ -174,7 +174,8 @@
 
 template <class Epi, class Sched, bool ALIGN_EPI = true>
 __device__ __forceinline__ void gemm_phase(LAS unsigned char* lds, const Gemm g, const Sched& S, const Epi& E) {
-    const int tid = threadIdx.x, wid = __builtin_amdgcn_readfirstlane(tid >> 6), lane = tid & 63, wr = wid >> 2, wc = wid & 3, fr = lane & 15, fq = lane >> 4;
+    int tid = threadIdx.x; asm volatile("" : "+v"(tid));
+    const int wid = __builtin_amdgcn_readfirstlane(tid >> 6), lane = tid & 63, wr = wid >> 2, wc = wid & 3, fr = lane & 15, fq = lane >> 4;
     const int K = g.K, nt = K / BK, lda = g.lda;
     unsigned voffA[2], voffB[2];
 #pragma unroll
@@ -283,7 +284,8 @@
     static_assert(OFF_TAB + 512 <= 131072, "FA LDS");
     constexpr int KCH = DQK / 8, KPT = 64 * KCH / 512, VPT = DV * 8 / 512;
     static_assert(KPT * 512 == 64 * KCH && VPT * 512 == DV * 8, "FA staging");
-    const int tid = threadIdx.x, lane = tid & 63, w = __builtin_amdgcn_readfirstlane(tid >> 6), r = lane & 31, hh = lane >> 5;
+    int tid = threadIdx.x; asm volatile("" : "+v"(tid));
+    const int lane = tid & 63, w = __builtin_amdgcn_readfirstlane(tid >> 6), r = lane & 31, hh = lane >> 5;
     const int q0 = qb * 256, qw0 = q0 + w * 32, qpos = qw0 + r;
     const int bhk = (MODE == 1) ? b * (A.nheads / A.kv_group) + h / A.kv_group : b * A.nheads + h;
 
@@ -572,33 +574,55 @@
     }
 }
 
-struct Seg { int in_idx; int src_off; int K; int Nsrc; int col0; int ncols; int dst_mib; int dst_boff; int drow0; int gain_idx; int gain_off; int inter; };
-#define SEG_FFN(L) \
-    {I_F1G, (L) * D_MODEL * D_FF, D_MODEL, D_FF, 0, D_FF, 488 + 44 * (2 * (L)), 0, 0, I_NORM_FFN1, (L) * D_MODEL, 1}, \
-    {I_F1U, (L) * D_MODEL * D_FF, D_MODEL, D_FF, 0, D_FF, 488 + 44 * (2 * (L)), 0, 128, I_NORM_FFN1, (L) * D_MODEL, 1}, \
-    {I_F1D, (L) * D_MODEL * D_FF, D_FF, D_MODEL, 0, D_MODEL, 840 + 22 * (2 * (L)), 0, 0, -1, 0, 0}, \
-    {I_F2G, (L) * D_MODEL * D_FF, D_MODEL, D_FF, 0, D_FF, 488 + 44 * (2 * (L) + 1), 0, 0, I_NORM_FFN2, (L) * D_MODEL, 1}, \
-    {I_F2U, (L) * D_MODEL * D_FF, D_MODEL, D_FF, 0, D_FF, 488 + 44 * (2 * (L) + 1), 0, 128, I_NORM_FFN2, (L) * D_MODEL, 1}, \
-    {I_F2D, (L) * D_MODEL * D_FF, D_FF, D_MODEL, 0, D_MODEL, 840 + 22 * (2 * (L) + 1), 0, 0, -1, 0, 0}, \
-    {I_MEM_WKV, (L) * D_MODEL * 1024, D_MODEL, 1024, 0, 1024, 1135, 0, (L) * 1024, I_NORM_MEM, (L) * D_MODEL, 0}
+struct Seg { int in_idx; int src_off; int K; int Nsrc; int col0; int ncols; int dst_mib; int drow0; int gain_idx; int gain_off; int inter; int start; };
 __device__ const Seg SEGS[] = {
-    SEG_FFN(0), SEG_FFN(1), SEG_FFN(2), SEG_FFN(3),
-    {I_CONV_WIN, 0, D_MODEL, 6656, 0, 6656, 1016, 0, 0, I_NORM_MIX, 0 * D_MODEL, 0},
-    {I_CONV_WOUT, 0, K_OUT, D_MODEL, 0, D_MODEL, 1088, 0, 0, -1, 0, 0},
-    {I_MLA_WIN, 0, D_MODEL, 1600, 0, 1024, 1042, 0, 0, I_NORM_MIX, 1 * D_MODEL, 0},
-    {I_MLA_WIN, 0, D_MODEL, 1600, 1088, 512, 1042, 0, 1024, I_NORM_MIX, 1 * D_MODEL, 0},
-    {I_MLA_WIN, 0, D_MODEL, 1600, 1024, 64, 1042, 0, 1536, I_NORM_MIX, 1 * D_MODEL, 0},
-    {I_MLA_WQB, 0, 512, 3072, 0, 3072, 1128, 0, 0, I_MLA_QAN, 0, 0},
-    {I_MLA_WKVB, 0, 512, 4096, 0, 4096, 1131, 0, 0, I_MLA_KVAN, 0, 0},
-    {I_MLA_WOUT, 0, K_OUT, D_MODEL, 0, D_MODEL, 1098, 0, 0, -1, 0, 0},
-    {I_SWA_WIN, 0, D_MODEL, 3072, 0, 3072, 1049, 0, 0, I_NORM_MIX, 2 * D_MODEL, 0},
-    {I_SWA_WOUT, 0, K_OUT, D_MODEL, 0, D_MODEL, 1108, 0, 0, -1, 0, 0},
-    {I_FOX_WIN, 0, D_MODEL, 6688, 0, 6144, 1061, 0, 0, I_NORM_MIX, 3 * D_MODEL, 0},
-    {I_FOX_WIN, 0, D_MODEL, 6688, 6176, 512, 1061, 0, 6144, I_NORM_MIX, 3 * D_MODEL, 0},
-    {I_FOX_WIN, 0, D_MODEL, 6688, 6144, 32, 1061, 0, 6656, I_NORM_MIX, 3 * D_MODEL, 0},
-    {I_FOX_WOUT, 0, K_OUT, D_MODEL, 0, D_MODEL, 1118, 0, 0, -1, 0, 0},
+    {I_F1G, 0, 2048, 5632, 0, 5632, 488, 0, I_NORM_FFN1, 0, 1, 0},
+    {I_F1U, 0, 2048, 5632, 0, 5632, 488, 128, I_NORM_FFN1, 0, 1, 5632},
+    {I_MEM_WKV, 0, 2048, 1024, 0, 1024, 1135, 0, I_NORM_MEM, 0, 0, 11264},
+    {I_MEM_WKV, 2097152, 2048, 1024, 0, 1024, 1135, 1024, I_NORM_MEM, 2048, 0, 12288},
+    {I_MEM_WKV, 4194304, 2048, 1024, 0, 1024, 1135, 2048, I_NORM_MEM, 4096, 0, 13312},
+    {I_MEM_WKV, 6291456, 2048, 1024, 0, 1024, 1135, 3072, I_NORM_MEM, 6144, 0, 14336},
+    {I_F1D, 0, 5632, 2048, 0, 2048, 840, 0, -1, 0, 0, 15360},
+    {I_CONV_WIN, 0, 2048, 6656, 0, 6656, 1016, 0, I_NORM_MIX, 0, 0, 20992},
+    {I_CONV_WOUT, 0, 2560, 2048, 0, 2048, 1088, 0, -1, 0, 0, 27648},
+    {I_F2G, 0, 2048, 5632, 0, 5632, 532, 0, I_NORM_FFN2, 0, 1, 30208},
+    {I_F2U, 0, 2048, 5632, 0, 5632, 532, 128, I_NORM_FFN2, 0, 1, 35840},
+    {I_F2D, 0, 5632, 2048, 0, 2048, 862, 0, -1, 0, 0, 41472},
+    {I_F1G, 11534336, 2048, 5632, 0, 5632, 576, 0, I_NORM_FFN1, 2048, 1, 47104},
+    {I_F1U, 11534336, 2048, 5632, 0, 5632, 576, 128, I_NORM_FFN1, 2048, 1, 52736},
+    {I_F1D, 11534336, 5632, 2048, 0, 2048, 884, 0, -1, 0, 0, 58368},
+    {I_MLA_WIN, 0, 2048, 1600, 0, 1024, 1042, 0, I_NORM_MIX, 2048, 0, 64000},
+    {I_MLA_WIN, 0, 2048, 1600, 1088, 512, 1042, 1024, I_NORM_MIX, 2048, 0, 65024},
+    {I_MLA_WIN, 0, 2048, 1600, 1024, 64, 1042, 1536, I_NORM_MIX, 2048, 0, 65536},
+    {I_MLA_WQB, 0, 512, 3072, 0, 3072, 1128, 0, I_MLA_QAN, 0, 0, 65600},
+    {I_MLA_WKVB, 0, 512, 4096, 0, 4096, 1131, 0, I_MLA_KVAN, 0, 0, 66368},
+    {I_MLA_WOUT, 0, 2560, 2048, 0, 2048, 1098, 0, -1, 0, 0, 67392},
+    {I_F2G, 11534336, 2048, 5632, 0, 5632, 620, 0, I_NORM_FFN2, 2048, 1, 69952},
+    {I_F2U, 11534336, 2048, 5632, 0, 5632, 620, 128, I_NORM_FFN2, 2048, 1, 75584},
+    {I_F2D, 11534336, 5632, 2048, 0, 2048, 906, 0, -1, 0, 0, 81216},
+    {I_F1G, 23068672, 2048, 5632, 0, 5632, 664, 0, I_NORM_FFN1, 4096, 1, 86848},
+    {I_F1U, 23068672, 2048, 5632, 0, 5632, 664, 128, I_NORM_FFN1, 4096, 1, 92480},
+    {I_F1D, 23068672, 5632, 2048, 0, 2048, 928, 0, -1, 0, 0, 98112},
+    {I_SWA_WIN, 0, 2048, 3072, 0, 3072, 1049, 0, I_NORM_MIX, 4096, 0, 103744},
+    {I_SWA_WOUT, 0, 2560, 2048, 0, 2048, 1108, 0, -1, 0, 0, 106816},
+    {I_F2G, 23068672, 2048, 5632, 0, 5632, 708, 0, I_NORM_FFN2, 4096, 1, 109376},
+    {I_F2U, 23068672, 2048, 5632, 0, 5632, 708, 128, I_NORM_FFN2, 4096, 1, 115008},
+    {I_F2D, 23068672, 5632, 2048, 0, 2048, 950, 0, -1, 0, 0, 120640},
+    {I_F1G, 34603008, 2048, 5632, 0, 5632, 752, 0, I_NORM_FFN1, 6144, 1, 126272},
+    {I_F1U, 34603008, 2048, 5632, 0, 5632, 752, 128, I_NORM_FFN1, 6144, 1, 131904},
+    {I_F1D, 34603008, 5632, 2048, 0, 2048, 972, 0, -1, 0, 0, 137536},
+    {I_FOX_WIN, 0, 2048, 6688, 0, 6144, 1061, 0, I_NORM_MIX, 6144, 0, 143168},
+    {I_FOX_WIN, 0, 2048, 6688, 6176, 512, 1061, 6144, I_NORM_MIX, 6144, 0, 149312},
+    {I_FOX_WIN, 0, 2048, 6688, 6144, 32, 1061, 6656, I_NORM_MIX, 6144, 0, 149824},
+    {I_FOX_WOUT, 0, 2560, 2048, 0, 2048, 1118, 0, -1, 0, 0, 149856},
+    {I_F2G, 34603008, 2048, 5632, 0, 5632, 796, 0, I_NORM_FFN2, 6144, 1, 152416},
+    {I_F2U, 34603008, 2048, 5632, 0, 5632, 796, 128, I_NORM_FFN2, 6144, 1, 158048},
+    {I_F2D, 34603008, 5632, 2048, 0, 2048, 994, 0, -1, 0, 0, 163680},
 };
-constexpr int NSEG = sizeof(SEGS) / sizeof(Seg);
+constexpr int NSEG = 42, NITEMS = 169312, P0_ITEMS = 36192;
+struct Slot { int phase, blk0, nblk, it0, it1; };
+constexpr Slot SLOTS[] = {{1, 192, 64, 36192, 42336}, {3, 64, 192, 42336, 60768}, {6, 128, 128, 60768, 73056}, {8, 128, 128, 73056, 85344}, {10, 224, 32, 85344, 88416}, {15, 128, 128, 88416, 100704}, {17, 128, 128, 100704, 112992}, {19, 128, 128, 112992, 125280}, {23, 128, 128, 125280, 137568}, {25, 128, 128, 137568, 149856}, {27, 96, 160, 149856, 165216}, {31, 128, 128, 165216, 169312}};
+constexpr int NSLOT = 12;
 
 __device__ __forceinline__ void p0_item(const float* W, int K, int Nsrc, int n0src, bf16_t* WT, int drow, const float* gain, LAS float* scr, int k0, int lane) {
     float v[32];
@@ -680,10 +704,22 @@
 
 constexpr int RING_BYTES = 131072, LDSCTL_OFF = RING_BYTES, LDS_BYTES = 147456;
 constexpr int CW_BAR = 4096;
-constexpr int NPHASES = 35;
+constexpr int NPHASES = 33;
 
 struct Args { const float* in[N_INPUTS]; float* out; unsigned char* ws; int ph_lo, ph_hi; };
 static_assert(sizeof(Args) == N_INPUTS * 8 + 8 + 8 + 8, "Args has no padding");
+
+__device__ __forceinline__ void convert_range(const Args& args, unsigned char* ws, LAS float* scr, int it0, int it1, int widx, int nw, int lane) {
+    int sg = 0;
+    for (int it = it0 + widx; it < it1; it += nw) {
+        while (sg + 1 < NSEG && it >= SEGS[sg + 1].start) ++sg;
+        const Seg s = SEGS[sg];
+        const int nbc = s.ncols / 32, rr = it - s.start, kb = rr / nbc, nb = rr % nbc, n = 32 * nb;
+        const int drow = s.drow0 + (s.inter ? (((n >> 7) << 8) + (n & 127)) : n);
+        const float* gain = s.gain_idx >= 0 ? args.in[s.gain_idx] + s.gain_off : nullptr;
+        p0_item(args.in[s.in_idx] + s.src_off, s.K, s.Nsrc, s.col0 + n, (bf16_t*)(ws + (size_t)s.dst_mib * MiB), drow, gain, scr, 64 * kb, lane);
+    }
+}
 
 __global__ void __launch_bounds__(512, 2) trunk_fwd(Args args) {
     extern __shared__ __attribute__((aligned(16))) unsigned char lds_raw[];
@@ -692,6 +728,7 @@
     const int G = gridDim.x, bx = blockIdx.x;
     const int vcu = (G % 8 == 0) ? (bx % 8) * (G / 8) + bx / 8 : bx;
     const int gw = vcu * 8 + wave, NGW = G * 8, NT = NGW * 64;
+    const bool plan_ok = (G == 256);
 #define LANE_ ({ int t_ = threadIdx.x; asm volatile("" : "+v"(t_)); t_ & 63; })
 #define GT_ (gw * 64 + LANE_)
     unsigned char* ws = args.ws;
@@ -707,126 +744,131 @@
     bf16_t* KBUF = (bf16_t*)(ws + WS_KBUF); bf16_t* VTBUF = (bf16_t*)(ws + WS_VTBUF);
     float* OUT = args.out;
 
-    int ph = 0;
-#define PH_ON (lo <= ph && ph < hi)
-#define PH_END do { if (lo <= ph && ph + 1 < hi) xcd_barrier(bar); ++ph; } while (0)
+#define PH(id) if (lo <= (id) && (id) < hi)
+#define BAR(id) do { if (lo <= (id) && (id) + 1 < hi) xcd_barrier(bar); } while (0)
+#define GEMM_PHASE_C(EPI_T, E_INIT, Aptr, Bptr, M_, N_, K_, LDA_, C_) do { pg8::Gemm g_{(Aptr), (Bptr), (M_), (N_), (K_), (LDA_)}; pg8::StaticOrder S_; S_.init((M_), (N_), G, (C_)); \
+        EPI_T E_ E_INIT; pg8::gemm_phase<EPI_T, pg8::StaticOrder, true>(lds, g_, S_, E_); } while (0)
 #define GEMM_PHASE(EPI_T, E_INIT, Aptr, Bptr, M_, N_, K_, LDA_) do { pg8::Gemm g_{(Aptr), (Bptr), (M_), (N_), (K_), (LDA_)}; pg8::StaticOrder S_; S_.init((M_), (N_), G, bx); \
         EPI_T E_ E_INIT; pg8::gemm_phase<EPI_T, pg8::StaticOrder, true>(lds, g_, S_, E_); } while (0)
 #define COMMA ,
-
-    if (PH_ON) {
-        LAS float* scr = (LAS float*)(lds + wave * 8448);
-        int it = gw, base = 0; const int lane_p0 = LANE_;
-        for (int sg = 0; sg < NSEG; ++sg) {
-            const Seg s = SEGS[sg];
-            const int nbc = s.ncols / 32, n_it = (s.K / 64) * nbc;
-            const float* W = args.in[s.in_idx] + s.src_off;
-            bf16_t* WT = (bf16_t*)(ws + (size_t)s.dst_mib * MiB);
-            const float* gain = s.gain_idx >= 0 ? args.in[s.gain_idx] + s.gain_off : nullptr;
-            for (; it < base + n_it; it += NGW) {
-                const int rr = it - base, kb = rr / nbc, nb = rr % nbc, n = 32 * nb;
-                const int drow = s.drow0 + (s.inter ? (((n >> 7) << 8) + (n & 127)) : n);
-                p0_item(W, s.K, s.Nsrc, s.col0 + n, WT, drow, gain, scr, 64 * kb, lane_p0);
-            }
-            base += n_it;
-        }
+#define TAIL_SLOT(k, id) do { static_assert(SLOTS[k].phase == (id), "slot/phase"); if (plan_ok && bx >= SLOTS[k].blk0) \
+        convert_range(args, ws, (LAS float*)(lds + wave * 8448), SLOTS[k].it0, SLOTS[k].it1, (bx - SLOTS[k].blk0) * 8 + wave, SLOTS[k].nblk * 8, LANE_); } while (0)
+
+    PH(0) {
+        convert_range(args, ws, (LAS float*)(lds + wave * 8448), 0, plan_ok ? P0_ITEMS : NITEMS, gw, NGW, LANE_);
         rowinit_items(args.in[I_X], XB, PSUM, MTOK, gw, NGW, LANE_);
         rowinit_items(args.in[I_MEM], MEMB, PSMEM, MMEM, gw, NGW, LANE_);
         { u32x4* z1 = (u32x4*)(ws + WS_WIN1 + (size_t)1600 * D_MODEL * 2); const int n1 = 192 * D_MODEL * 2 / 16; for (int i = GT_; i < n1; i += NT) z1[i] = (u32x4){0u, 0u, 0u, 0u};
           u32x4* z3 = (u32x4*)(ws + WS_WIN3 + (size_t)6688 * D_MODEL * 2); const int n3 = 224 * D_MODEL * 2 / 16; for (int i = GT_; i < n3; i += NT) z3[i] = (u32x4){0u, 0u, 0u, 0u}; }
     }
-    PH_END;
-    if (PH_ON) GEMM_PHASE(pg8::EpiScale<32 COMMA false>, {MKV COMMA 4096 COMMA PSMEM COMMA 32 COMMA 0 COMMA 1.0f / D_MODEL COMMA nullptr}, MEMB, (const bf16_t*)(ws + WS_WMKV), MMEM, 4096, D_MODEL, D_MODEL);
-    PH_END;
-    if (PH_ON) {
-        for (int L = 0; L < 4; ++L) {
-            headnorm_items<128>(MKV, 4096, L * 1024, 128, 4, args.in[I_MEM_KN] + L * 128, MK + (size_t)L * 16 * 256 * 128, 128, 0, MEM_LEN, MMEM, gw, NGW, LANE_);
-            vtrans_items(MKV, 4096, L * 1024 + 512, 128, 4, 128, MVT + (size_t)L * 16 * 128 * 256, MEM_LEN, BATCH, lds + wave * 4352, gw, NGW, LANE_);
-        }
-    }
-    PH_END;
-
-#define FFN_PHASES(L, WHICH, BASEP) \
-    if (PH_ON) GEMM_PHASE(pg8::EpiSwiGLU, {HID COMMA PSUM}, XB, (const bf16_t*)(ws + WS_WGU + (size_t)(2 * (L) + (WHICH)) * WGU_BYTES), MTOK, N_GU, D_MODEL, D_MODEL); \
-    PH_END; \
-    if (PH_ON) GEMM_PHASE(pg8::EpiResid, {(BASEP) COMMA OUT COMMA XB COMMA PSUM COMMA 0.5f}, HID, (const bf16_t*)(ws + WS_WD + (size_t)(2 * (L) + (WHICH)) * WD_BYTES), MTOK, D_MODEL, D_FF, D_FF); \
-    PH_END;
-#define OUT_PHASE(L) \
-    if (PH_ON) GEMM_PHASE(pg8::EpiResid, {OUT COMMA OUT COMMA XB COMMA PSUM COMMA 1.0f}, CAT, (const bf16_t*)(ws + WS_WOUT + (size_t)(L) * WOUT_BYTES), MTOK, D_MODEL, K_OUT, K_OUT); \
-    PH_END;
+    BAR(0);
+
+#define GU_PHASE(id, L, WHICH) PH(id) GEMM_PHASE(pg8::EpiSwiGLU, {HID COMMA PSUM}, XB, (const bf16_t*)(ws + WS_WGU + (size_t)(2 * (L) + (WHICH)) * WGU_BYTES), MTOK, N_GU, D_MODEL, D_MODEL)
+#define DN_PHASE(id, L, WHICH, BASEP) PH(id) GEMM_PHASE(pg8::EpiResid, {(BASEP) COMMA OUT COMMA XB COMMA PSUM COMMA 0.5f}, HID, (const bf16_t*)(ws + WS_WD + (size_t)(2 * (L) + (WHICH)) * WD_BYTES), MTOK, D_MODEL, D_FF, D_FF); BAR(id)
+#define OUT_PHASE(id, L) PH(id) GEMM_PHASE(pg8::EpiResid, {OUT COMMA OUT COMMA XB COMMA PSUM COMMA 1.0f}, CAT, (const bf16_t*)(ws + WS_WOUT + (size_t)(L) * WOUT_BYTES), MTOK, D_MODEL, K_OUT, K_OUT); BAR(id)
 #define MEM_FA(L, UPITCH, MQCOL) do { FaArgs fa_; fa_.Q = U; fa_.q_pitch = (UPITCH); fa_.q_col0 = (MQCOL); fa_.q_hstride = 128; fa_.K = MK + (size_t)(L) * 16 * 256 * 128; fa_.Vt = MVT + (size_t)(L) * 16 * 128 * 256; \
         fa_.Skv = MEM_LEN; fa_.kv_group = 1; fa_.nheads = 4; fa_.O = CAT; fa_.o_pitch = K_OUT; fa_.o_col0 = 2048; fa_.qgain = args.in[I_MEM_QN] + (L) * 128; fa_.bias = nullptr; fa_.sinks = nullptr; \
         fa_.qscale = 0.08838834764831845f * LOG2E; \
         for (int i_ = bx; i_ < 16 * 8; i_ += G) fa_unit<128, 128, 3>(lds, fa_, (i_ >> 3) >> 2, (i_ >> 3) & 3, i_ & 7); } while (0)
 
-    FFN_PHASES(0, 0, args.in[I_X])
-    if (PH_ON) GEMM_PHASE(pg8::EpiScale<32 COMMA false>, {U COMMA NIN0 COMMA PSUM COMMA 32 COMMA 0 COMMA 1.0f / D_MODEL COMMA nullptr}, XB, (const bf16_t*)(ws + WS_WIN0), MTOK, NIN0, D_MODEL, D_MODEL);
-    PH_END;
-    if (PH_ON) { conv_items(U, args.in[I_CONV_W], CAT, GT_, NT); MEM_FA(0, NIN0, 6144); }
-    PH_END;
-    OUT_PHASE(0)
-    FFN_PHASES(0, 1, OUT)
-
-    FFN_PHASES(1, 0, OUT)
-    if (PH_ON) GEMM_PHASE(pg8::EpiScale<32 COMMA true>, {U COMMA NIN1 COMMA PSUM COMMA 32 COMMA 0 COMMA 1.0f / D_MODEL COMMA UPS}, XB, (const bf16_t*)(ws + WS_WIN1), MTOK, NIN1, D_MODEL, D_MODEL);
-    PH_END;
-    if (PH_ON) {
+    PH(1) {
+        GEMM_PHASE(pg8::EpiSwiGLU, {HID COMMA PSUM}, XB, (const bf16_t*)(ws + WS_WGU), MTOK, N_GU, D_MODEL, D_MODEL);
+        GEMM_PHASE_C(pg8::EpiScale<32 COMMA false>, {MKV COMMA 4096 COMMA PSMEM COMMA 32 COMMA 0 COMMA 1.0f / D_MODEL COMMA nullptr}, MEMB, (const bf16_t*)(ws + WS_WMKV), MMEM, 4096, D_MODEL, D_MODEL, plan_ok ? ((bx + 128) & 255) : bx);
+        TAIL_SLOT(0, 1);
+    }
+    BAR(1);
+    DN_PHASE(2, 0, 0, args.in[I_X]);
+    PH(3) {
+        GEMM_PHASE(pg8::EpiScale<32 COMMA false>, {U COMMA NIN0 COMMA PSUM COMMA 32 COMMA 0 COMMA 1.0f / D_MODEL COMMA nullptr}, XB, (const bf16_t*)(ws + WS_WIN0), MTOK, NIN0, D_MODEL, D_MODEL);
+        if (!plan_ok || bx >= 64) {
+            const int widx = plan_ok ? (bx - 64) * 8 + wave : gw, nw = plan_ok ? 192 * 8 : NGW;
+            for (int L = 0; L < 4; ++L) {
+                headnorm_items<128>(MKV, 4096, L * 1024, 128, 4, args.in[I_MEM_KN] + L * 128, MK + (size_t)L * 16 * 256 * 128, 128, 0, MEM_LEN, MMEM, widx, nw, LANE_);
+                vtrans_items(MKV, 4096, L * 1024 + 512, 128, 4, 128, MVT + (size_t)L * 16 * 128 * 256, MEM_LEN, BATCH, lds + wave * 8448, widx, nw, LANE_);
+            }
+        }
+        TAIL_SLOT(1, 3);
+    }
+    BAR(3);
+    PH(4) { conv_items(U, args.in[I_CONV_W], CAT, GT_, NT); MEM_FA(0, NIN0, 6144); }
+    BAR(4);
+    OUT_PHASE(5, 0);
+    PH(6) { GEMM_PHASE(pg8::EpiSwiGLU, {HID COMMA PSUM}, XB, (const bf16_t*)(ws + WS_WGU + (size_t)1 * WGU_BYTES), MTOK, N_GU, D_MODEL, D_MODEL); TAIL_SLOT(2, 6); }
+    BAR(6);
+    DN_PHASE(7, 0, 1, OUT);
+
+    PH(8) { GEMM_PHASE(pg8::EpiSwiGLU, {HID COMMA PSUM}, XB, (const bf16_t*)(ws + WS_WGU + (size_t)2 * WGU_BYTES), MTOK, N_GU, D_MODEL, D_MODEL); TAIL_SLOT(3, 8); }
+    BAR(8);
+    DN_PHASE(9, 1, 0, OUT);
+    PH(10) { GEMM_PHASE(pg8::EpiScale<32 COMMA true>, {U COMMA NIN1 COMMA PSUM COMMA 32 COMMA 0 COMMA 1.0f / D_MODEL COMMA UPS}, XB, (const bf16_t*)(ws + WS_WIN1), MTOK, NIN1, D_MODEL, D_MODEL); TAIL_SLOT(4, 10); }
+    BAR(10);
+    PH(11) {
         GEMM_PHASE(pg8::EpiScale<8 COMMA false>, {QM COMMA 3072 COMMA UPS COMMA 32 COMMA 0 COMMA 1.0f / 512.0f COMMA nullptr}, U, (const bf16_t*)(ws + WS_WQB), MTOK, 3072, 512, NIN1);
         GEMM_PHASE(pg8::EpiScale<8 COMMA false>, {KVM COMMA 4096 COMMA UPS COMMA 32 COMMA 8 COMMA 1.0f / 512.0f COMMA nullptr}, U + 512, (const bf16_t*)(ws + WS_WKVB), MTOK, 4096, 512, NIN1);
     }
-    PH_END;
-    if (PH_ON) {
+    BAR(11);
+    PH(12) {
         headnorm_items<128>(KVM, 4096, 0, 256, 16, args.in[I_MLA_KN], KBUF, 192, 0, SEQ, MTOK, gw, NGW, LANE_);
         mla_krope_items(U, NIN1, 1536, args.in[I_MLA_KN] + 128, KBUF, gw, NGW, LANE_);
-        vtrans_items(KVM, 4096, 128, 256, 16, 128, VTBUF, SEQ, BATCH, lds + wave * 4352, gw, NGW, LANE_);
-    }
-    PH_END;
-    if (PH_ON) {
+        vtrans_items(KVM, 4096, 128, 256, 16, 128, VTBUF, SEQ, BATCH, lds + wave * 8448, gw, NGW, LANE_);
+    }
+    BAR(12);
+    PH(13) {
         FaArgs fa; fa.Q = QM; fa.q_pitch = 3072; fa.q_col0 = 0; fa.q_hstride = 192; fa.K = KBUF; fa.Vt = VTBUF; fa.Skv = SEQ; fa.kv_group = 1; fa.nheads = 16;
         fa.O = CAT; fa.o_pitch = K_OUT; fa.o_col0 = 0; fa.qgain = args.in[I_MLA_QN]; fa.bias = nullptr; fa.sinks = nullptr; fa.qscale = 0.07216878364870323f * LOG2E;
         for (int j = bx; j < 64 * 4; j += G) { const int bh = j >> 2, q4 = j & 3; for (int k = 0; k < 2; ++k) fa_unit<192, 128, 0>(lds, fa, bh >> 4, bh & 15, k ? q4 : 7 - q4); }
         MEM_FA(1, NIN1, 1024);
     }
-    PH_END;
-    OUT_PHASE(1)
-    FFN_PHASES(1, 1, OUT)
-
-    FFN_PHASES(2, 0, OUT)
-    if (PH_ON) GEMM_PHASE(pg8::EpiScale<32 COMMA false>, {U COMMA NIN2 COMMA PSUM COMMA 32 COMMA 0 COMMA 1.0f / D_MODEL COMMA nullptr}, XB, (const bf16_t*)(ws + WS_WIN2), MTOK, NIN2, D_MODEL, D_MODEL);
-    PH_END;
-    if (PH_ON) {
+    BAR(13);
+    OUT_PHASE(14, 1);
+    PH(15) { GEMM_PHASE(pg8::EpiSwiGLU, {HID COMMA PSUM}, XB, (const bf16_t*)(ws + WS_WGU + (size_t)3 * WGU_BYTES), MTOK, N_GU, D_MODEL, D_MODEL); TAIL_SLOT(5, 15); }
+    BAR(15);
+    DN_PHASE(16, 1, 1, OUT);
+
+    PH(17) { GEMM_PHASE(pg8::EpiSwiGLU, {HID COMMA PSUM}, XB, (const bf16_t*)(ws + WS_WGU + (size_t)4 * WGU_BYTES), MTOK, N_GU, D_MODEL, D_MODEL); TAIL_SLOT(6, 17); }
+    BAR(17);
+    DN_PHASE(18, 2, 0, OUT);
+    PH(19) { GEMM_PHASE(pg8::EpiScale<32 COMMA false>, {U COMMA NIN2 COMMA PSUM COMMA 32 COMMA 0 COMMA 1.0f / D_MODEL COMMA nullptr}, XB, (const bf16_t*)(ws + WS_WIN2), MTOK, NIN2, D_MODEL, D_MODEL); TAIL_SLOT(7, 19); }
+    BAR(19);
+    PH(20) {
         headnorm_items<64>(U, NIN2, 2048, 64, 4, args.in[I_SWA_KN], KBUF, 64, 0, SEQ, MTOK, gw, NGW, LANE_);
-        vtrans_items(U, NIN2, 2304, 64, 4, 64, VTBUF, SEQ, BATCH, lds + wave * 4352, gw, NGW, LANE_);
-    }
-    PH_END;
-    if (PH_ON) {
+        vtrans_items(U, NIN2, 2304, 64, 4, 64, VTBUF, SEQ, BATCH, lds + wave * 8448, gw, NGW, LANE_);
+    }
+    BAR(20);
+    PH(21) {
         FaArgs fa; fa.Q = U; fa.q_pitch = NIN2; fa.q_col0 = 0; fa.q_hstride = 64; fa.K = KBUF; fa.Vt = VTBUF; fa.Skv = SEQ; fa.kv_group = 8; fa.nheads = 32;
         fa.O = CAT; fa.o_pitch = K_OUT; fa.o_col0 = 0; fa.qgain = args.in[I_SWA_QN]; fa.bias = args.in[I_REL_BIAS]; fa.sinks = args.in[I_SWA_SINKS]; fa.qscale = 0.125f * LOG2E;
         for (int i = bx; i < 128 * 8; i += G) { const int bh = i >> 3; fa_unit<64, 64, 1>(lds, fa, bh >> 5, bh & 31, i & 7); }
         MEM_FA(2, NIN2, 2560);
     }
-    PH_END;
-    OUT_PHASE(2)
-    FFN_PHASES(2, 1, OUT)
-
-    FFN_PHASES(3, 0, OUT)
-    if (PH_ON) GEMM_PHASE(pg8::EpiScale<32 COMMA false>, {U COMMA NIN3 COMMA PSUM COMMA 32 COMMA 0 COMMA 1.0f / D_MODEL COMMA nullptr}, XB, (const bf16_t*)(ws + WS_WIN3), MTOK, NIN3, D_MODEL, D_MODEL);
-    PH_END;
-    if (PH_ON) {
+    BAR(21);
+    OUT_PHASE(22, 2);
+    PH(23) { GEMM_PHASE(pg8::EpiSwiGLU, {HID COMMA PSUM}, XB, (const bf16_t*)(ws + WS_WGU + (size_t)5 * WGU_BYTES), MTOK, N_GU, D_MODEL, D_MODEL); TAIL_SLOT(8, 23); }
+    BAR(23);
+    DN_PHASE(24, 2, 1, OUT);
+
+    PH(25) { GEMM_PHASE(pg8::EpiSwiGLU, {HID COMMA PSUM}, XB, (const bf16_t*)(ws + WS_WGU + (size_t)6 * WGU_BYTES), MTOK, N_GU, D_MODEL, D_MODEL); TAIL_SLOT(9, 25); }
+    BAR(25);
+    DN_PHASE(26, 3, 0, OUT);
+    PH(27) { GEMM_PHASE(pg8::EpiScale<32 COMMA false>, {U COMMA NIN3 COMMA PSUM COMMA 32 COMMA 0 COMMA 1.0f / D_MODEL COMMA nullptr}, XB, (const bf16_t*)(ws + WS_WIN3), MTOK, NIN3, D_MODEL, D_MODEL); TAIL_SLOT(10, 27); }
+    BAR(27);
+    PH(28) {
         headnorm_items<64>(U, NIN3, 2048, 64, 32, args.in[I_FOX_KN], KBUF, 64, 0, SEQ, MTOK, gw, NGW, LANE_);
-        vtrans_items(U, NIN3, 4096, 64, 32, 64, VTBUF, SEQ, BATCH, lds + wave * 4352, gw, NGW, LANE_);
+        vtrans_items(U, NIN3, 4096, 64, 32, 64, VTBUF, SEQ, BATCH, lds + wave * 8448, gw, NGW, LANE_);
         fox_scan_items(U, NIN3, 6656, args.in[I_FOX_BF], CB, gw, NGW, LANE_);
     }
-    PH_END;
-    if (PH_ON) {
+    BAR(28);
+    PH(29) {
         FaArgs fa; fa.Q = U; fa.q_pitch = NIN3; fa.q_col0 = 0; fa.q_hstride = 64; fa.K = KBUF; fa.Vt = VTBUF; fa.Skv = SEQ; fa.kv_group = 1; fa.nheads = 32;
         fa.O = CAT; fa.o_pitch = K_OUT; fa.o_col0 = 0; fa.qgain = args.in[I_FOX_QN]; fa.bias = CB; fa.sinks = nullptr; fa.qscale = 0.125f * LOG2E;
         for (int j = bx; j < 128 * 4; j += G) { const int bh = j >> 2, q4 = j & 3; for (int k = 0; k < 2; ++k) fa_unit<64, 64, 2>(lds, fa, bh >> 5, bh & 31, k ? q4 : 7 - q4); }
         MEM_FA(3, NIN3, 6144);
     }
-    PH_END;
-    OUT_PHASE(3)
-    FFN_PHASES(3, 1, OUT)
+    BAR(29);
+    OUT_PHASE(30, 3);
+    PH(31) { GEMM_PHASE(pg8::EpiSwiGLU, {HID COMMA PSUM}, XB, (const bf16_t*)(ws + WS_WGU + (size_t)7 * WGU_BYTES), MTOK, N_GU, D_MODEL, D_MODEL); TAIL_SLOT(11, 31); }
+    BAR(31);
+    DN_PHASE(32, 3, 1, OUT);
 }
 
 extern "C" void kernel_launch(void* const* d_in, const int* in_sizes, int n_in, void* d_out, int out_size, void* d_ws, size_t ws_size, hipStream_t stream) {
```

After: 6.096 ms. -2.7%, faster.
